# Performance work log

Hardware: AMD Instinct MI355X
Metric: run time of the kernel (lower is better)

The kernel has to match this reference:

```python
"""Two layers of a bidirectional hybrid encoder trunk, applied with the same weights to two request groups.

Inputs:
  x_prompt (BATCH, SEQ, D_MODEL), x_sample (DEC_BATCH, DEC_SEQ, D_MODEL): residual streams
  c_prompt (BATCH, D_MODEL), c_sample (DEC_BATCH, D_MODEL): per-sequence conditioning vectors
Outputs:
  (y_prompt (BATCH, SEQ, D_MODEL), y_sample (DEC_BATCH, DEC_SEQ, D_MODEL))

Layer pattern: even layers = [2-D neighbourhood attention | multi-scale pooling] as parallel head groups,
odd layers = [windowed GQA with sink | short gated conv] as parallel head groups; each followed by a SwiGLU FFN.
All sub-layers: RMSNorm pre-norm, adaLN shift/scale/gate from c, plain residual add. Final RMSNorm.
"""
import jax, jax.numpy as jnp
from jax import lax

D_MODEL = 1024
BATCH = 4
SEQ = 4096
DEPTH = 2
DEC_BATCH = 2
DEC_SEQ = 16384

HEAD_DIM = 64
MIX_WIDTH = D_MODEL
NA_HEADS = (MIX_WIDTH // 2) // HEAD_DIM
NA_WIDTH = NA_HEADS * HEAD_DIM
GRID_W = 64
NA_WIN_ROWS = 8
NA_WIN_COLS = 16
POOL_WIDTH = MIX_WIDTH - NA_WIDTH
POOL_WINDOWS = (2, 4, 8, 16)
POOL_GROUPS = len(POOL_WINDOWS)
POOL_GROUP_DIM = POOL_WIDTH // POOL_GROUPS
EVEN_IN = 3 * NA_WIDTH + POOL_WIDTH
SWA_HEADS = 8
SWA_KV_HEADS = 2
SWA_WIDTH = SWA_HEADS * HEAD_DIM
SWA_KV_WIDTH = SWA_KV_HEADS * HEAD_DIM
SWA_WINDOW = 128
SWA_BLOCK = 128
CONV_WIDTH = MIX_WIDTH - SWA_WIDTH
CONV_K = 3
ODD_IN = SWA_WIDTH + 2 * SWA_KV_WIDTH + 3 * CONV_WIDTH
D_FF = -(-(8 * D_MODEL) // (3 * 256)) * 256
ROPE_THETA = 10000.0
EPS = 1e-6
N_EVEN = (DEPTH + 1) // 2
N_ODD = DEPTH // 2


def _rmsnorm(x, g):
    xf = x.astype(jnp.float32)
    y = xf * lax.rsqrt(jnp.mean(xf * xf, axis=-1, keepdims=True) + EPS)
    return (y * g.astype(jnp.float32)).astype(x.dtype)


def _modulate(h, shift, scale):
    return h * (1 + scale[:, None, :]) + shift[:, None, :]


def _rope(x):
    L = x.shape[1]
    inv = 1.0 / (ROPE_THETA ** (jnp.arange(0, HEAD_DIM, 2, dtype=jnp.float32) / HEAD_DIM))
    ang = jnp.arange(L, dtype=jnp.float32)[:, None] * inv[None, :]
    cos = jnp.cos(ang)[None, :, None, :]
    sin = jnp.sin(ang)[None, :, None, :]
    x1, x2 = jnp.split(x.astype(jnp.float32), 2, axis=-1)
    out = jnp.concatenate([x1 * cos - x2 * sin, x1 * sin + x2 * cos], axis=-1)
    return out.astype(x.dtype)


def _neighbourhood_attention(q, k, v, rpb):
    B, L, H, Dh = q.shape
    rows = L // GRID_W
    wr = min(NA_WIN_ROWS, rows)
    r = jnp.arange(rows)
    row_start = jnp.clip(r - wr // 2, 0, rows - wr)
    key_rows = row_start[:, None] + jnp.arange(wr)[None, :]
    cq = jnp.arange(GRID_W)
    col_start = jnp.clip(cq - NA_WIN_COLS // 2, 0, GRID_W - NA_WIN_COLS)
    kc = jnp.arange(GRID_W)
    col_ok = (kc[None, :] >= col_start[:, None]) & (kc[None, :] < col_start[:, None] + NA_WIN_COLS)
    qg = q.reshape(B, rows, GRID_W, H, Dh)
    kg = k.reshape(B, rows, GRID_W, H, Dh)[:, key_rows]
    vg = v.reshape(B, rows, GRID_W, H, Dh)[:, key_rows]
    s = jnp.einsum('brqhd,brikhd->bhrqik', qg, kg).astype(jnp.float32) * (Dh ** -0.5)
    dr = key_rows - r[:, None] + (NA_WIN_ROWS - 1)
    dc = jnp.clip(kc[None, :] - cq[:, None], -(NA_WIN_COLS - 1), NA_WIN_COLS - 1) + (NA_WIN_COLS - 1)
    bias = rpb.astype(jnp.float32)[:, dr][..., dc]
    bias = bias.transpose(0, 1, 3, 2, 4)
    s = jnp.where(col_ok[None, None, None, :, None, :], s + bias[None], -jnp.inf)
    p = jax.nn.softmax(s.reshape(B, H, rows, GRID_W, wr * GRID_W), axis=-1)
    p = p.reshape(B, H, rows, GRID_W, wr, GRID_W).astype(v.dtype)
    out = jnp.einsum('bhrqik,brikhd->brqhd', p, vg)
    return out.reshape(B, L, H * Dh)


def _multiscale_pool(u, w_grp, scale):
    B, L, _ = u.shape
    ug = u.reshape(B, L, POOL_GROUPS, POOL_GROUP_DIM)
    cs = jnp.cumsum(ug.astype(jnp.float32), axis=1)
    cs = jnp.pad(cs, ((0, 0), (1, 0), (0, 0), (0, 0)))
    t = jnp.arange(L)
    pooled = []
    for g, w in enumerate(POOL_WINDOWS):
        lo = jnp.clip(t - w // 2, 0, L)
        hi = jnp.clip(t - w // 2 + w, 0, L)
        csg = cs[:, :, g]
        cnt = (hi - lo).astype(jnp.float32)[None, :, None]
        pooled.append((csg[:, hi] - csg[:, lo]) / cnt)
    mixed = jnp.stack(pooled, axis=2) - ug.astype(jnp.float32)
    y = jnp.einsum('blgc,gce->blge', mixed.astype(u.dtype), w_grp)
    return y.reshape(B, L, POOL_WIDTH) * scale


def _window_gqa_sink(q, k, v, sink):
    B, L, Hq, Dh = q.shape
    Hkv = k.shape[2]
    G = Hq // Hkv
    nb = L // SWA_BLOCK
    qb = q.reshape(B, nb, SWA_BLOCK, Hkv, G, Dh)
    pad = ((0, 0), (SWA_BLOCK, SWA_BLOCK), (0, 0), (0, 0))
    kp = jnp.pad(k, pad)
    vp = jnp.pad(v, pad)
    idx = jnp.arange(nb)[:, None] * SWA_BLOCK + jnp.arange(3 * SWA_BLOCK)[None, :]
    kb = kp[:, idx]
    vb = vp[:, idx]
    s = jnp.einsum('bnqhgd,bnkhd->bhgnqk', qb, kb).astype(jnp.float32) * (Dh ** -0.5)
    qpos = jnp.arange(nb)[:, None] * SWA_BLOCK + jnp.arange(SWA_BLOCK)[None, :]
    kpos = idx - SWA_BLOCK
    ok = (jnp.abs(qpos[:, :, None] - kpos[:, None, :]) <= SWA_WINDOW) & (kpos >= 0)[:, None, :] & (kpos < L)[:, None, :]
    s = jnp.where(ok[None, None, None], s, -jnp.inf)
    sink_l = sink.astype(jnp.float32).reshape(Hkv, G)[None, :, :, None, None, None]
    m = jnp.maximum(jnp.max(s, axis=-1, keepdims=True), sink_l)
    e = jnp.exp(s - m)
    p = e / (jnp.sum(e, axis=-1, keepdims=True) + jnp.exp(sink_l - m))
    out = jnp.einsum('bhgnqk,bnkhd->bnqhgd', p.astype(v.dtype), vb)
    return out.reshape(B, L, Hq * Dh)


def _gated_short_conv(bg, cg, xin, w, b):
    u = cg * xin
    L = u.shape[1]
    up = jnp.pad(u, ((0, 0), (CONV_K // 2, CONV_K // 2), (0, 0)))
    conv = b
    for j in range(CONV_K):
        conv = conv + up[:, j:j + L] * w[j]
    return bg * conv


def _even_mixer(h, w_in, rpb, pool_w, pool_scale, w_out):
    B, L, _ = h.shape
    z = h @ w_in
    q, k, v, u = jnp.split(z, [NA_WIDTH, 2 * NA_WIDTH, 3 * NA_WIDTH], axis=-1)
    shp = (B, L, NA_HEADS, HEAD_DIM)
    a = _neighbourhood_attention(q.reshape(shp), k.reshape(shp), v.reshape(shp), rpb)
    p = _multiscale_pool(u, pool_w, pool_scale)
    return jnp.concatenate([a, p], axis=-1) @ w_out


def _odd_mixer(h, w_in, sink, conv_w, conv_b, w_out):
    B, L, _ = h.shape
    z = h @ w_in
    s1 = SWA_WIDTH
    s2 = s1 + SWA_KV_WIDTH
    s3 = s2 + SWA_KV_WIDTH
    s4 = s3 + CONV_WIDTH
    s5 = s4 + CONV_WIDTH
    q, k, v, bg, cg, xin = jnp.split(z, [s1, s2, s3, s4, s5], axis=-1)
    q = _rope(q.reshape(B, L, SWA_HEADS, HEAD_DIM))
    k = _rope(k.reshape(B, L, SWA_KV_HEADS, HEAD_DIM))
    v = v.reshape(B, L, SWA_KV_HEADS, HEAD_DIM)
    a = _window_gqa_sink(q, k, v, sink)
    d = _gated_short_conv(bg, cg, xin, conv_w, conv_b)
    return jnp.concatenate([a, d], axis=-1) @ w_out


def _swiglu(h, w1, w3, w2):
    return (jax.nn.silu(h @ w1) * (h @ w3)) @ w2


def _trunk(x, c, ada_w, ada_b, norm_g, final_g, ffn_w1, ffn_w3, ffn_w2,
           even_w_in, na_rpb, pool_w, pool_scale, even_w_out,
           odd_w_in, swa_sink, conv_w, conv_b, odd_w_out):
    c_act = jax.nn.silu(c)
    for i in range(DEPTH):
        mod = c_act @ ada_w[i] + ada_b[i]
        sh1, sc1, g1, sh2, sc2, g2 = jnp.split(mod, 6, axis=-1)
        h = _modulate(_rmsnorm(x, norm_g[i, 0]), sh1, sc1)
        j = i // 2
        if i % 2 == 0:
            mix = _even_mixer(h, even_w_in[j], na_rpb[j], pool_w[j], pool_scale[j], even_w_out[j])
        else:
            mix = _odd_mixer(h, odd_w_in[j], swa_sink[j], conv_w[j], conv_b[j], odd_w_out[j])
        x = x + g1[:, None, :] * mix
        h = _modulate(_rmsnorm(x, norm_g[i, 1]), sh2, sc2)
        x = x + g2[:, None, :] * _swiglu(h, ffn_w1[i], ffn_w3[i], ffn_w2[i])
    return _rmsnorm(x, final_g)


def setup_inputs(seed: int = 0) -> dict:
    key = jax.random.key(seed)
    ks = jax.random.split(key, 24)
    f32 = jnp.float32
    n = lambda k, s: jax.random.normal(k, s, dtype=f32)
    D = D_MODEL
    return {
        "x_prompt": n(ks[0], (BATCH, SEQ, D)),
        "x_sample": n(ks[1], (DEC_BATCH, DEC_SEQ, D)),
        "c_prompt": n(ks[2], (BATCH, D)),
        "c_sample": n(ks[3], (DEC_BATCH, D)),
        "ada_w": n(ks[4], (DEPTH, D, 6 * D)) * (0.5 * D ** -0.5),
        "ada_b": n(ks[5], (DEPTH, 6 * D)) * 0.01,
        "norm_g": 1.0 + 0.01 * n(ks[6], (DEPTH, 2, D)),
        "final_g": 1.0 + 0.01 * n(ks[7], (D,)),
        "ffn_w1": n(ks[8], (DEPTH, D, D_FF)) * D ** -0.5,
        "ffn_w3": n(ks[9], (DEPTH, D, D_FF)) * D ** -0.5,
        "ffn_w2": n(ks[10], (DEPTH, D_FF, D)) * D_FF ** -0.5,
        "even_w_in": n(ks[11], (N_EVEN, D, EVEN_IN)) * D ** -0.5,
        "na_rpb": n(ks[12], (N_EVEN, NA_HEADS, 2 * NA_WIN_ROWS - 1, 2 * NA_WIN_COLS - 1)) * 0.1,
        "pool_w": n(ks[13], (N_EVEN, POOL_GROUPS, POOL_GROUP_DIM, POOL_GROUP_DIM)) * POOL_GROUP_DIM ** -0.5,
        "pool_scale": 1.0 + 0.02 * n(ks[14], (N_EVEN, POOL_WIDTH)),
        "even_w_out": n(ks[15], (N_EVEN, MIX_WIDTH, D)) * MIX_WIDTH ** -0.5,
        "odd_w_in": n(ks[16], (N_ODD, D, ODD_IN)) * D ** -0.5,
        "swa_sink": n(ks[17], (N_ODD, SWA_HEADS)) * 0.5,
        "conv_w": n(ks[18], (N_ODD, CONV_K, CONV_WIDTH)) * CONV_K ** -0.5,
        "conv_b": n(ks[19], (N_ODD, CONV_WIDTH)) * 0.01,
        "odd_w_out": n(ks[20], (N_ODD, MIX_WIDTH, D)) * MIX_WIDTH ** -0.5,
    }


def reference(x_prompt, x_sample, c_prompt, c_sample, ada_w, ada_b, norm_g, final_g,
              ffn_w1, ffn_w3, ffn_w2, even_w_in, na_rpb, pool_w, pool_scale, even_w_out,
              odd_w_in, swa_sink, conv_w, conv_b, odd_w_out):
    y_prompt = _trunk(x_prompt, c_prompt, ada_w, ada_b, norm_g, final_g, ffn_w1, ffn_w3, ffn_w2,
                      even_w_in, na_rpb, pool_w, pool_scale, even_w_out,
                      odd_w_in, swa_sink, conv_w, conv_b, odd_w_out)
    y_sample = _trunk(x_sample, c_sample, ada_w, ada_b, norm_g, final_g, ffn_w1, ffn_w3, ffn_w2,
                      even_w_in, na_rpb, pool_w, pool_scale, even_w_out,
                      odd_w_in, swa_sink, conv_w, conv_b, odd_w_out)
    return (y_prompt, y_sample)
```

## Files before the change

### kernel.hip

```cpp
#include <hip/hip_runtime.h>
#include <hip/hip_cooperative_groups.h>
#include <cstdio>
#include <cstdint>
namespace cg = cooperative_groups;
#define TID_TAB_OFF (143360 + 64)
__device__ __forceinline__ int hw_slot() { return (int)(__builtin_amdgcn_s_getreg((5 << 11) | 4) & 63u); }
__device__ __forceinline__ int my_lane() { unsigned z = 0u; asm volatile("" : "+v"(z)); return (int)__builtin_amdgcn_mbcnt_hi(~0u, __builtin_amdgcn_mbcnt_lo(~0u, z)); }
__device__ __forceinline__ int my_tid() {
    extern __shared__ __attribute__((aligned(16))) unsigned char lds_raw[];
    const volatile __attribute__((address_space(3))) int* tab = (const volatile __attribute__((address_space(3))) int*)((__attribute__((address_space(3))) unsigned char*)lds_raw + TID_TAB_OFF);
    const int w = __builtin_amdgcn_readfirstlane(tab[hw_slot()]); return w * 64 + my_lane();
}
namespace pg8 {
#define PG8_LAS __attribute__((address_space(3)))
typedef unsigned short bf16_t;
typedef short bf16x8 __attribute__((ext_vector_type(8)));
typedef float f32x4 __attribute__((ext_vector_type(4)));
typedef unsigned u32x4 __attribute__((ext_vector_type(4)));
constexpr int BM = 256, BK = 64, HALF = 128, HTB = HALF * BK * 2  , STAGE_BYTES = 8 * HTB, NXCD = 8, WGM = 8;

__host__ __device__ __forceinline__ int lds_byte(int r, int c) { const int st = (r >> 4) * 2 + (c >> 5), rr = r & 15, cc = c & 31, ob = rr * 64 + cc * 2; return st * 1024 + (ob ^ (((ob >> 9) & 1) << 5)); }
__host__ __device__ __forceinline__ void stage_rc(int b, int& R, int& C) { const int st = b / 1024, sb = b % 1024, swz = sb ^ (((sb >> 9) & 1) << 5); R = (st >> 1) * 16 + swz / 64; C = (st & 1) * 32 + (swz % 64) / 2; }
__host__ __device__ __forceinline__ int perm32(int rho) { const int n = rho >> 4, i = rho & 15; return 8 * (i >> 2) + 4 * n + (i & 3); }

struct Unit { int pm, pn; };
struct Gemm { const bf16_t* A; const bf16_t* Bt; int M, N, K; };

struct StaticOrder {
    int nM, nN, nwg, G, c;
    __host__ __device__ void init(int M, int N, int G_, int c_) { nM = M / BM; nN = N / BM; nwg = nM * nN; G = G_; c = c_; }
    __host__ __device__ bool next(int i, Unit& u) const {
        const long L = (long)i * G + c; if (L >= nwg) return false;
        int wgid = (int)L; { const int q = nwg / NXCD, r = nwg % NXCD, xcd = wgid % NXCD, off = wgid / NXCD; wgid = (xcd < r ? xcd * (q + 1) : r * (q + 1) + (xcd - r) * q) + off; }
        const int nig = WGM * nN, gid = wgid / nig, fm = gid * WGM, gsz = (nM - fm) < WGM ? (nM - fm) : WGM;
        u.pm = fm + ((wgid % nig) % gsz); u.pn = (wgid % nig) / gsz; return true;
    }
    __device__ __forceinline__ void a_ready(const Unit&) const {}
    __device__ __forceinline__ void done(const Unit&) const {}
};

typedef float f32x2_t __attribute__((ext_vector_type(2))); typedef __bf16 bf16x2_t __attribute__((ext_vector_type(2)));
__device__ __forceinline__ unsigned cvt_pk_bf16(float lo, float hi) { f32x2_t v = {lo, hi}; bf16x2_t b = __builtin_convertvector(v, bf16x2_t); return __builtin_bit_cast(unsigned, b); }

__device__ __forceinline__ int epi_batch(int rbase) { return rbase < 16384 ? (rbase >> 12) : 4 + ((rbase - 16384) >> 14); }
struct EpiBf16R {
    static constexpr bool PERM = true, AFTER_DRAIN = false;
    bf16_t* O; int ldc; int rope_cols; const float* cosT; const float* sinT; const float* ssq; const float* sw; int swld;
    __device__ __forceinline__ void operator()(const f32x4 (&acc)[2][2][4][2], const Unit& u, int wr, int wc, int fr, int fq) const {
        const int row0 = u.pm * BM + wr * 64 + fr; const int col0 = u.pn * BM + wc * 32 + 8 * fq;
        const float* swp = sw + (size_t)epi_batch(u.pm * BM) * swld + col0;
        f32x4 swv[2][2]; float sq[8];
#pragma unroll
        for (int bj = 0; bj < 2; ++bj) { swv[bj][0] = *(const f32x4*)(swp + bj * HALF); swv[bj][1] = *(const f32x4*)(swp + bj * HALF + 4); }
#pragma unroll
        for (int rg = 0; rg < 8; ++rg) sq[rg] = ssq[row0 + (rg >> 2) * HALF + (rg & 3) * 16];
        const bool rope0 = col0 < rope_cols, rope1 = col0 + HALF < rope_cols;
        const int i0 = (col0 & 63) >> 1;
        f32x4 tb[2][2];
#define EPI_TBL(buf, rg) do { const int row_ = row0 + ((rg) >> 2) * HALF + ((rg) & 3) * 16; const size_t po_ = (size_t)(row_ & (row_ < 16384 ? 4095 : 16383)) * 32 + i0; \
            tb[buf][0] = *(const f32x4*)(cosT + po_); tb[buf][1] = *(const f32x4*)(sinT + po_); } while (0)
        if (rope0) EPI_TBL(0, 0);
        asm volatile("" ::: "memory");
#pragma unroll
        for (int rg = 0; rg < 8; ++rg) { const int ai = rg >> 2, m = rg & 3; const int row = row0 + ai * HALF + m * 16; bf16_t* rowp = O + (size_t)row * ldc + col0;
            if (rope0 && rg < 7) { if ((rg & 1) == 0) EPI_TBL(1, rg + 1); else EPI_TBL(0, rg + 1); }
            asm volatile("" ::: "memory");
            const float rstd = __builtin_amdgcn_rsqf(sq[rg] * (1.0f / 1024.0f) + 1e-6f);
#pragma unroll
            for (int bj = 0; bj < 2; ++bj) { f32x4 v0 = acc[ai][bj][m][0] * rstd + swv[bj][0], v1 = acc[ai][bj][m][1] * rstd + swv[bj][1];
                if (bj == 0 ? rope0 : rope1) { const f32x4 cs = tb[rg & 1][0], sn = tb[rg & 1][1];
                    f32x4 w0, w1;
                    w0[0] = v0[0] * cs[0] - v0[1] * sn[0]; w0[1] = v0[0] * sn[0] + v0[1] * cs[0];
                    w0[2] = v0[2] * cs[1] - v0[3] * sn[1]; w0[3] = v0[2] * sn[1] + v0[3] * cs[1];
                    w1[0] = v1[0] * cs[2] - v1[1] * sn[2]; w1[1] = v1[0] * sn[2] + v1[1] * cs[2];
                    w1[2] = v1[2] * cs[3] - v1[3] * sn[3]; w1[3] = v1[2] * sn[3] + v1[3] * cs[3];
                    v0 = w0; v1 = w1; }
                u32x4 w; w.x = cvt_pk_bf16(v0[0], v0[1]); w.y = cvt_pk_bf16(v0[2], v0[3]); w.z = cvt_pk_bf16(v1[0], v1[1]); w.w = cvt_pk_bf16(v1[2], v1[3]);
                *(u32x4*)(rowp + bj * HALF) = w; } }
#undef EPI_TBL
    }
};
__device__ __forceinline__ float silu_f(float x) { return x * __builtin_amdgcn_rcpf(1.0f + __builtin_amdgcn_exp2f(-1.4426950408889634f * x)); }
struct EpiSwiGLU {
    static constexpr bool PERM = true, AFTER_DRAIN = false;
    bf16_t* O; int ldc; const float* ssq; const float* sw;
    __device__ __forceinline__ void operator()(const f32x4 (&acc)[2][2][4][2], const Unit& u, int wr, int wc, int fr, int fq) const {
        const int row0 = u.pm * BM + wr * 64 + fr; const int col0 = u.pn * HALF + wc * 32 + 8 * fq;
        const float* swp = sw + (size_t)epi_batch(u.pm * BM) * 5632 + u.pn * BM + wc * 32 + 8 * fq;
        const f32x4 sg0 = *(const f32x4*)(swp), sg1 = *(const f32x4*)(swp + 4), su0 = *(const f32x4*)(swp + HALF), su1 = *(const f32x4*)(swp + HALF + 4);
        float sq[8];
#pragma unroll
        for (int rg = 0; rg < 8; ++rg) sq[rg] = ssq[row0 + (rg >> 2) * HALF + (rg & 3) * 16];
        asm volatile("" ::: "memory");
#pragma unroll
        for (int rg = 0; rg < 8; ++rg) { const int ai = rg >> 2, m = rg & 3; const int row = row0 + ai * HALF + m * 16; bf16_t* rowp = O + (size_t)row * ldc + col0;
                const float rstd = __builtin_amdgcn_rsqf(sq[rg] * (1.0f / 1024.0f) + 1e-6f);
                const f32x4 g0 = acc[ai][0][m][0] * rstd + sg0, g1 = acc[ai][0][m][1] * rstd + sg1, u0 = acc[ai][1][m][0] * rstd + su0, u1 = acc[ai][1][m][1] * rstd + su1;
                u32x4 w; w.x = cvt_pk_bf16(silu_f(g0[0]) * u0[0], silu_f(g0[1]) * u0[1]); w.y = cvt_pk_bf16(silu_f(g0[2]) * u0[2], silu_f(g0[3]) * u0[3]);
                w.z = cvt_pk_bf16(silu_f(g1[0]) * u1[0], silu_f(g1[1]) * u1[1]); w.w = cvt_pk_bf16(silu_f(g1[2]) * u1[2], silu_f(g1[3]) * u1[3]);
                *(u32x4*)rowp = w; }
    }
};
template <bool FUSE> struct EpiRes {
    static constexpr bool PERM = false, AFTER_DRAIN = false;
    const float* srcA; const float* srcB; float* out; const float* gate;
    float* ssqn; const float* gpn; bf16_t* xg;
    __device__ __forceinline__ void operator()(const f32x4 (&acc)[2][2][4][2], const Unit& u, int wr, int wc, int fr, int fq) const {
        const int rbase = u.pm * BM; const int row0 = rbase + wr * 64 + fr, col0 = u.pn * BM + wc * 32 + 4 * fq;
        const int b = epi_batch(rbase);
        const float* src = rbase < 16384 ? srcA : srcB - (size_t)16384 * 1024;
        const float* g = gate + (size_t)b * 6144 + col0; const float* gp = gpn + (size_t)b * 1024 + col0;
        const unsigned ob0 = (unsigned)(row0 * 1024 + col0) * 4u;
        const char* srcb = (const char*)src; char* outb = (char*)out; char* xgb = (char*)xg;
        f32x4 pre[2][8], gv[2], gpv[2]; float s2[4] = {0.f, 0.f, 0.f, 0.f};
#define EPI_RO(ai, m, co) (ob0 + (unsigned)(((ai) * HALF + (m) * 16) * 1024 + (co)) * 4u)
#define EPI_LD(buf, k) do { const int ai_ = (k) >> 1, cb_ = ((k) & 1) * HALF; \
            _Pragma("unroll") for (int n = 0; n < 2; ++n) { gv[n] = *(const f32x4*)(g + cb_ + n * 16); if (FUSE) gpv[n] = *(const f32x4*)(gp + cb_ + n * 16); } \
            _Pragma("unroll") for (int m = 0; m < 4; ++m) _Pragma("unroll") for (int n = 0; n < 2; ++n) pre[buf][m * 2 + n] = *(const f32x4*)(srcb + EPI_RO(ai_, m, cb_ + n * 16)); } while (0)
        EPI_LD(0, 0);
        asm volatile("" ::: "memory");
#pragma unroll
        for (int k = 0; k < 4; ++k) { const int ai = k >> 1, bj = k & 1, cb = bj * HALF;
#pragma unroll
            for (int m = 0; m < 4; ++m)
#pragma unroll
                for (int n = 0; n < 2; ++n) { const f32x4 o = pre[k & 1][m * 2 + n] + gv[n] * acc[ai][bj][m][n]; pre[k & 1][m * 2 + n] = o;
                    if (FUSE) s2[m] += (o[0] * o[0] + o[1] * o[1]) + (o[2] * o[2] + o[3] * o[3]); }
            const f32x4 gpc0 = gpv[0], gpc1 = gpv[1];
            if (k < 3) { if ((k & 1) == 0) EPI_LD(1, k + 1); else EPI_LD(0, k + 1); }
            asm volatile("" ::: "memory");
#pragma unroll
            for (int m = 0; m < 4; ++m)
#pragma unroll
                for (int n = 0; n < 2; ++n) { const unsigned ob = EPI_RO(ai, m, cb + n * 16); const f32x4 o = pre[k & 1][m * 2 + n];
                    *(f32x4*)(outb + ob) = o;
                    if (FUSE) { const f32x4 y = o * (n == 0 ? gpc0 : gpc1); *(unsigned long long*)(xgb + (ob >> 1)) = (unsigned long long)cvt_pk_bf16(y[0], y[1]) | ((unsigned long long)cvt_pk_bf16(y[2], y[3]) << 32); } }
            if (FUSE && bj == 1) {
#pragma unroll
                for (int m = 0; m < 4; ++m) { float t = s2[m]; s2[m] = 0.f; t += __shfl_xor(t, 16); t += __shfl_xor(t, 32); if (fq == 0) __hip_atomic_fetch_add(ssqn + row0 + ai * HALF + m * 16, t, __ATOMIC_RELAXED, __HIP_MEMORY_SCOPE_AGENT); } }
        }
#undef EPI_LD
#undef EPI_RO
    }
};

template <class Epi, class Sched, bool ALIGN_EPI = false, bool SP2 = false>
__device__ __forceinline__ void gemm_phase(PG8_LAS unsigned char* lds, const Gemm g, const Sched& S, const Epi& E) {
    int tid_ = my_tid(); asm volatile("" : "+v"(tid_));
    const int tid = tid_, wid = __builtin_amdgcn_readfirstlane(tid >> 6), lane = tid & 63, wr = wid >> 2, wc = wid & 3, fr = lane & 15, fq = lane >> 4;
    const int K = g.K, nt = K / BK;
    unsigned voffA[2], voffB[2];
#pragma unroll
    for (int i = 0; i < 2; ++i) { int R, C; stage_rc(tid * 16 + i * 8192, R, C); const int Rb = Epi::PERM ? ((R & ~31) + perm32(R & 31)) : R;
        voffA[i] = (unsigned)(R * K + C) * 2u; voffB[i] = (unsigned)(Rb * K + C) * 2u; }
    const size_t kstep = (size_t)(BK * 2);
    const size_t hstep = (size_t)HALF * K * 2;
    const size_t tstep = 2 * hstep;
    const unsigned ldsw = (unsigned)wid * 1024u;
    const int aoff = lds_byte(wr * 64 + fr, fq * 8), boff = lds_byte(wc * 32 + fr, fq * 8);
#define PG8_SA(b, h) (((b) * 2 + (h)) * HTB)
#define PG8_SB(b, h) ((4 + (b) * 2 + (h)) * HTB)
#define PG8_STAGE(bufoff, gbase, voff) do { _Pragma("unroll") for (int _i = 0; _i < 2; ++_i) \
        __builtin_amdgcn_global_load_lds((const unsigned*)((const char*)(gbase) + (voff)[_i]), (PG8_LAS unsigned*)(lds + (bufoff) + ldsw + _i * 8192), 16, 0, 0); } while (0)
#define PG8_LDA(dst, b, h) do { _Pragma("unroll") for (int m = 0; m < 4; ++m) _Pragma("unroll") for (int k = 0; k < 2; ++k) dst[m][k] = *(const PG8_LAS bf16x8*)(lds + PG8_SA(b, h) + aoff + m * 2048 + k * 1024); } while (0)
#define PG8_LDB(dst, b, h) do { _Pragma("unroll") for (int n = 0; n < 2; ++n) _Pragma("unroll") for (int k = 0; k < 2; ++k) dst[n][k] = *(const PG8_LAS bf16x8*)(lds + PG8_SB(b, h) + boff + n * 2048 + k * 1024); } while (0)
#define PG8_MMA(ai, bj, At, Bt) do { __builtin_amdgcn_s_setprio(1); _Pragma("unroll") for (int m = 0; m < 4; ++m) _Pragma("unroll") for (int n = 0; n < 2; ++n) _Pragma("unroll") for (int k = 0; k < 2; ++k) \
        acc[ai][bj][m][n] = __builtin_amdgcn_mfma_f32_16x16x32_bf16(Bt[n][k], At[m][k], acc[ai][bj][m][n], 0, 0, 0); __builtin_amdgcn_s_setprio(0); } while (0)
#define PG8_WAIT_V(n) asm volatile("s_waitcnt vmcnt(" #n ")" ::: "memory")
#define PG8_WAIT_L(n) asm volatile("s_waitcnt lgkmcnt(" #n ")" ::: "memory")
#define PG8_BAR __builtin_amdgcn_s_barrier()
#define PG8_SCHED __builtin_amdgcn_sched_barrier(0)
    Unit cur, nxt; int ui = 0;
    if (!S.next(0, cur)) return;
    f32x4 acc[2][2][4][2];
#pragma unroll
    for (int a = 0; a < 2; ++a)
#pragma unroll
        for (int b = 0; b < 2; ++b)
#pragma unroll
            for (int m = 0; m < 4; ++m)
#pragma unroll
                for (int n = 0; n < 2; ++n) acc[a][b][m][n] = (f32x4){0.f, 0.f, 0.f, 0.f};
    bf16x8 At[4][2], B0[2][2], B1[2][2];
    const char* cA = (const char*)g.A + (size_t)cur.pm * tstep; const char* cB = (const char*)g.Bt + (size_t)cur.pn * tstep;
    S.a_ready(cur);
    if constexpr (SP2) {
        PG8_STAGE(PG8_SB(0, 0), cB, voffB); PG8_STAGE(PG8_SB(0, 1), cB + hstep, voffB); PG8_STAGE(PG8_SA(0, 0), cA, voffA); PG8_STAGE(PG8_SA(0, 1), cA + hstep, voffA);
        if (wr == 1) PG8_BAR;
        PG8_WAIT_V(2); PG8_BAR;
        PG8_STAGE(PG8_SB(1, 0), cB + kstep, voffB); PG8_STAGE(PG8_SA(1, 0), cA + kstep, voffA); PG8_STAGE(PG8_SB(1, 1), cB + hstep + kstep, voffB);
        PG8_WAIT_V(6); PG8_BAR;
    } else {
        PG8_STAGE(PG8_SB(0, 0), cB, voffB); PG8_STAGE(PG8_SA(0, 0), cA, voffA); PG8_STAGE(PG8_SB(0, 1), cB + hstep, voffB); PG8_STAGE(PG8_SA(0, 1), cA + hstep, voffA);
        if (wr == 1) PG8_BAR;
        PG8_WAIT_V(4); PG8_BAR;
        PG8_STAGE(PG8_SB(1, 0), cB + kstep, voffB); PG8_STAGE(PG8_SA(1, 0), cA + kstep, voffA); PG8_STAGE(PG8_SB(1, 1), cB + hstep + kstep, voffB);
        PG8_WAIT_V(6); PG8_BAR;
    }
    for (;;) {
        const bool has_next = S.next(ui + 1, nxt);
        const char* nA = has_next ? (const char*)g.A + (size_t)nxt.pm * tstep : cA; const char* nB = has_next ? (const char*)g.Bt + (size_t)nxt.pn * tstep : cB;
        for (int t = 0; t < nt; t += 2) {
            const bool last = (t == nt - 2);
            const char* a1 = cA + (size_t)(t + 1) * kstep;
            const char* a2 = last ? nA : cA + (size_t)(t + 2) * kstep; const char* b2 = last ? nB : cB + (size_t)(t + 2) * kstep;
            const char* a3 = a2 + kstep; const char* b3 = b2 + kstep;
            if (last && has_next) S.a_ready(nxt);
            if constexpr (SP2) {
            PG8_LDB(B0, 0, 0); PG8_LDB(B1, 0, 1); PG8_SCHED; PG8_LDA(At, 0, 0); PG8_STAGE(PG8_SA(1, 1), a1 + hstep, voffA);
            PG8_WAIT_V(8); PG8_WAIT_L(0); PG8_BAR; PG8_MMA(0, 0, At, B0); PG8_MMA(0, 1, At, B1); PG8_BAR; PG8_SCHED;
            PG8_LDA(At, 0, 1); PG8_STAGE(PG8_SB(0, 0), b2, voffB); PG8_STAGE(PG8_SB(0, 1), b2 + hstep, voffB); PG8_STAGE(PG8_SA(0, 0), a2, voffA);
            PG8_WAIT_V(8); PG8_WAIT_L(0); PG8_BAR; PG8_MMA(1, 0, At, B0); PG8_MMA(1, 1, At, B1); PG8_BAR; PG8_SCHED;
            PG8_LDB(B0, 1, 0); PG8_LDB(B1, 1, 1); PG8_SCHED; PG8_LDA(At, 1, 0); PG8_STAGE(PG8_SA(0, 1), a2 + hstep, voffA);
            PG8_WAIT_V(8); PG8_WAIT_L(0); PG8_BAR; PG8_MMA(0, 0, At, B0); PG8_MMA(0, 1, At, B1); PG8_BAR; PG8_SCHED;
            PG8_LDA(At, 1, 1); PG8_STAGE(PG8_SB(1, 0), b3, voffB); PG8_STAGE(PG8_SB(1, 1), b3 + hstep, voffB); PG8_STAGE(PG8_SA(1, 0), a3, voffA);
            PG8_WAIT_V(8); PG8_WAIT_L(0); PG8_BAR; PG8_MMA(1, 0, At, B0); PG8_MMA(1, 1, At, B1); PG8_BAR; PG8_SCHED;
            } else {
            PG8_LDB(B0, 0, 0); PG8_SCHED; PG8_LDA(At, 0, 0); PG8_STAGE(PG8_SA(1, 1), a1 + hstep, voffA);
            PG8_WAIT_L(8); PG8_BAR; PG8_WAIT_L(0); PG8_MMA(0, 0, At, B0); PG8_BAR; PG8_SCHED;
            PG8_LDB(B1, 0, 1); PG8_STAGE(PG8_SB(0, 0), b2, voffB);
            PG8_BAR; PG8_WAIT_L(0); PG8_MMA(0, 1, At, B1); PG8_BAR;
            PG8_LDA(At, 0, 1); PG8_STAGE(PG8_SA(0, 0), a2, voffA);
            PG8_BAR; PG8_WAIT_L(0); PG8_MMA(1, 0, At, B0); PG8_BAR; PG8_SCHED;
            PG8_STAGE(PG8_SB(0, 1), b2 + hstep, voffB);
            PG8_WAIT_V(6); PG8_BAR; PG8_MMA(1, 1, At, B1); PG8_BAR;
            PG8_LDB(B0, 1, 0); PG8_SCHED; PG8_LDA(At, 1, 0); PG8_STAGE(PG8_SA(0, 1), a2 + hstep, voffA);
            PG8_WAIT_L(8); PG8_BAR; PG8_WAIT_L(0); PG8_MMA(0, 0, At, B0); PG8_BAR; PG8_SCHED;
            PG8_LDB(B1, 1, 1); PG8_STAGE(PG8_SB(1, 0), b3, voffB);
            PG8_BAR; PG8_WAIT_L(0); PG8_MMA(0, 1, At, B1); PG8_BAR;
            PG8_LDA(At, 1, 1); PG8_STAGE(PG8_SA(1, 0), a3, voffA);
            PG8_BAR; PG8_WAIT_L(0); PG8_MMA(1, 0, At, B0); PG8_BAR; PG8_SCHED;
            PG8_STAGE(PG8_SB(1, 1), b3 + hstep, voffB);
            PG8_WAIT_V(6); PG8_BAR; PG8_MMA(1, 1, At, B1); PG8_BAR;
            }
        }
        if constexpr (ALIGN_EPI) { if (wr == 0) PG8_BAR; }
        if constexpr (!Epi::AFTER_DRAIN) { E(acc, cur, wr, wc, fr, fq); S.done(cur); }
        if (!has_next) break;
#pragma unroll
        for (int a = 0; a < 2; ++a)
#pragma unroll
            for (int b = 0; b < 2; ++b)
#pragma unroll
                for (int m = 0; m < 4; ++m)
#pragma unroll
                    for (int n = 0; n < 2; ++n) acc[a][b][m][n] = (f32x4){0.f, 0.f, 0.f, 0.f};
        cur = nxt; cA = nA; cB = nB; ++ui;
        if constexpr (ALIGN_EPI) { if (wr == 1) PG8_BAR; }
    }
    PG8_WAIT_V(0);
    if constexpr (!ALIGN_EPI) { if (wr == 0) PG8_BAR; }
    PG8_BAR;
    if constexpr (Epi::AFTER_DRAIN) { E.fused(acc, cur, wr, wc, fr, fq, lds, wid, lane); S.done(cur); }
#undef PG8_SA
#undef PG8_SB
#undef PG8_STAGE
#undef PG8_LDA
#undef PG8_LDB
#undef PG8_MMA
#undef PG8_WAIT_V
#undef PG8_WAIT_L
#undef PG8_BAR
#undef PG8_SCHED
}
}

constexpr int D = 1024, TP = 16384, TS = 32768, T = TP + TS, LP = 4096, LS = 16384, NB = 6, DFF = 2816;
constexpr int EVEN_IN = 2048, ODD_IN = 2304;
constexpr float EPS = 1e-6f, LOG2E = 1.4426950408889634f;
constexpr int NWAVES = 8, GRID = 256;
constexpr size_t MiB = 1u << 20;
constexpr size_t WS_MOD = 0;
constexpr size_t WS_CTL = 512 * 1024;
constexpr size_t WS_COS = 1 * MiB, WS_SIN = 3 * MiB;
constexpr size_t WS_WINE = 6 * MiB;
constexpr size_t WS_WOE = 10 * MiB;
constexpr size_t WS_WINO = 12 * MiB;
constexpr size_t WS_WOO = 17 * MiB;
constexpr size_t WS_W13 = 19 * MiB;
constexpr size_t WS_W2 = 41 * MiB;
constexpr size_t WS_PW = 52 * MiB;
constexpr size_t WS_HA = 54 * MiB;
constexpr size_t WS_ZR = 150 * MiB;
constexpr size_t WS_H2 = 414 * MiB;
constexpr size_t WS_END = 510 * MiB;
constexpr size_t WS_GP = 640 * 1024;
constexpr size_t WS_SWIN = 5 * MiB;
constexpr size_t WS_SWUP = 5 * MiB + 128 * 1024;
constexpr size_t WS_S = 53 * MiB;
constexpr int LDS_BYTES = 147456;

#define LAS __attribute__((address_space(3)))
typedef unsigned short bf16;
typedef unsigned v4u __attribute__((ext_vector_type(4)));
typedef unsigned v2u __attribute__((ext_vector_type(2)));
typedef float f32x4 __attribute__((ext_vector_type(4)));
typedef float f32x16 __attribute__((ext_vector_type(16)));
typedef short bf16x8 __attribute__((ext_vector_type(8)));
typedef short s16x4 __attribute__((ext_vector_type(4)));
#define LDS_WAIT() asm volatile("s_waitcnt lgkmcnt(0)" ::: "memory")
__device__ __forceinline__ unsigned f2bf(float f) { unsigned u = __builtin_bit_cast(unsigned, f); return (u + 0x7fffu + ((u >> 16) & 1u)) >> 16; }
__device__ __forceinline__ unsigned pk2(float lo, float hi) { return f2bf(lo) | (f2bf(hi) << 16); }
__device__ __forceinline__ float bflo(unsigned w) { return __builtin_bit_cast(float, w << 16); }
__device__ __forceinline__ float bfhi(unsigned w) { return __builtin_bit_cast(float, w & 0xffff0000u); }
__device__ __forceinline__ float wave_sum(float v) {
#pragma unroll
    for (int o = 1; o < 64; o <<= 1) v += __shfl_xor(v, o);
    return v;
}
__device__ __forceinline__ int crow(int r, int hi) { return (r & 3) + 8 * (r >> 2) + 4 * hi; }

struct Args {
    const float *x_p, *x_s, *c_p, *c_s, *ada_w, *ada_b, *norm_g, *final_g, *w1, *w3, *w2, *even_w_in, *rpb, *pool_w, *pool_scale, *even_w_out,
                *odd_w_in, *sink, *conv_w, *conv_b, *odd_w_out;
    float* out; unsigned char* ws;
};

template <class RowMap>
__device__ __forceinline__ void p0_transpose_item(const float* W, int K, int N, bf16* WT, LAS float* scr, int item, int lane, RowMap rowmap) {
    const int nblk = N / 32, kb = item / nblk, nb = item % nblk, k0 = 64 * kb, n0 = 32 * nb;
#pragma unroll 8
    for (int i = 0; i < 32; ++i) { const int kk = 2 * i + (lane >> 5); scr[kk * 33 + (lane & 31)] = W[(size_t)(k0 + kk) * N + n0 + (lane & 31)]; }
    LDS_WAIT(); asm volatile("" ::: "memory");
    const int c = lane & 7;
#pragma unroll
    for (int j = 0; j < 4; ++j) { const int n = (lane >> 3) + 8 * j; const LAS float* s = scr + (8 * c) * 33 + n;
        v4u o; o.x = pk2(s[0 * 33], s[1 * 33]); o.y = pk2(s[2 * 33], s[3 * 33]); o.z = pk2(s[4 * 33], s[5 * 33]); o.w = pk2(s[6 * 33], s[7 * 33]);
        *(v4u*)(WT + (size_t)rowmap(n0 + n) * K + k0 + 8 * c) = o; }
    LDS_WAIT(); asm volatile("" ::: "memory");
}
struct MapId { __device__ __forceinline__ int operator()(int n) const { return n; } };
struct MapRope { __device__ __forceinline__ int operator()(int n) const { if (n >= 640) return n; const int d = n & 63; return (n & ~63) + ((d & 31) << 1) + (d >> 5); } };
struct MapW1 { __device__ __forceinline__ int operator()(int n) const { return ((n >> 7) << 8) + (n & 127); } };
struct MapW3 { __device__ __forceinline__ int operator()(int n) const { return ((n >> 7) << 8) + 128 + (n & 127); } };

__device__ __forceinline__ int batch_of(int row) { return row < TP ? (row >> 12) : 4 + ((row - TP) >> 14); }

__device__ __forceinline__ void norm_row(const float* xrow, const float* gam, const float* sc, bf16* orow, float* sq, int lane) {
    const f32x4* xr = (const f32x4*)xrow + lane;
    f32x4 v[4]; float s = 0.f;
#pragma unroll
    for (int j = 0; j < 4; ++j) { v[j] = xr[64 * j]; s += (v[j].x * v[j].x + v[j].y * v[j].y) + (v[j].z * v[j].z + v[j].w * v[j].w); }
    s = wave_sum(s); if (lane == 0) *sq = s;
    unsigned long long* o8 = (unsigned long long*)orow + lane;
#pragma unroll
    for (int j = 0; j < 4; ++j) { const f32x4 g = ((const f32x4*)gam)[lane + 64 * j], a = ((const f32x4*)sc)[lane + 64 * j];
        const f32x4 y = v[j] * g * (a + 1.0f);
        o8[64 * j] = (unsigned long long)pk2(y.x, y.y) | ((unsigned long long)pk2(y.z, y.w) << 32); }
}
__device__ __forceinline__ void p1_phase(const Args& A, LAS unsigned char* lds, int tid, int lane, int wave, int G) {
    const float* mod = (const float*)(A.ws + WS_MOD);
    float* GP = (float*)(A.ws + WS_GP);
    for (int i = blockIdx.x * NWAVES * 64 + tid; i < 4 * NB * D; i += G * NWAVES * 64) { const int sidx = i / (NB * D), b = (i / D) % NB, k = i & 1023; const int l = sidx >> 1, wh = sidx & 1;
        GP[i] = A.norm_g[sidx * D + k] * (1.0f + mod[((size_t)l * NB + b) * 6144 + wh * 3072 + 1024 + k]); }
    LAS float* shv = (LAS float*)lds;
    LAS float* part = (LAS float*)(lds + 24576);
    float* SWin = (float*)(A.ws + WS_SWIN); float* SWup = (float*)(A.ws + WS_SWUP);
    for (int cb = blockIdx.x; cb < 244; cb += G) {
        const float* W; int N, n0, l, wh, kind; int r = cb;
        if (r < 32) { kind = 0; l = 0; wh = 0; W = A.even_w_in; N = EVEN_IN; n0 = r * 64; }
        else if (r < 68) { r -= 32; kind = 1; l = 1; wh = 0; W = A.odd_w_in; N = ODD_IN; n0 = r * 64; }
        else { r -= 68; const int q = r / 44; l = q >> 1; kind = 2 + (q & 1); wh = 1; W = (kind == 2 ? A.w1 : A.w3) + (size_t)l * D * DFF; N = DFF; n0 = (r % 44) * 64; }
        __syncthreads();
        for (int i = tid; i < NB * D; i += NWAVES * 64) { const int b = i >> 10, k = i & 1023; shv[i] = mod[((size_t)l * NB + b) * 6144 + wh * 3072 + k]; }
        __syncthreads();
        const int n = n0 + lane; const float* w = W + n; float acc[NB] = {0.f, 0.f, 0.f, 0.f, 0.f, 0.f}; const int k0 = wave * 128;
#pragma unroll 16
        for (int k = 0; k < 128; ++k) { const float wv = w[(size_t)(k0 + k) * N];
#pragma unroll
            for (int b = 0; b < NB; ++b) acc[b] += shv[b * D + k0 + k] * wv; }
#pragma unroll
        for (int b = 0; b < NB; ++b) part[(wave * NB + b) * 64 + lane] = acc[b];
        __syncthreads();
        if (wave < NB) { float sm = 0.f;
#pragma unroll
            for (int w8 = 0; w8 < NWAVES; ++w8) sm += part[(w8 * NB + wave) * 64 + lane];
            const int nn = kind == 1 ? MapRope()(n) : (kind == 2 ? MapW1()(n) : (kind == 3 ? MapW3()(n) : n));
            float* dst = kind < 2 ? SWin + ((size_t)l * NB + wave) * ODD_IN : SWup + ((size_t)l * NB + wave) * 5632; dst[nn] = sm; }
    }
    __syncthreads();
    const int gw = blockIdx.x * NWAVES + wave, NGW = G * NWAVES;
    bf16* H = (bf16*)(A.ws + WS_HA); float* S0 = (float*)(A.ws + WS_S);
    for (int m = gw; m < T; m += NGW) {
        const int b = batch_of(m); const float* xrow = m < TP ? A.x_p + (size_t)m * D : A.x_s + (size_t)(m - TP) * D;
        norm_row(xrow, A.norm_g, mod + (size_t)b * 6144 + 1024, H + (size_t)m * D, S0 + m, lane);
    }
}

#define MFMA32(a, b, c) __builtin_amdgcn_mfma_f32_32x32x16_bf16((a), (b), (c), 0, 0, 0)
struct KVFrag { bf16x8 kf[4]; v4u vld[4]; };
__device__ __forceinline__ void flash_load(KVFrag& f, const bf16* Kp, const bf16* Vp, int ldz, int lane) {
    const int r32 = lane & 31, hi = lane >> 5;
#pragma unroll
    for (int ds = 0; ds < 4; ++ds) f.kf[ds] = *(const bf16x8*)(Kp + (size_t)r32 * ldz + 16 * ds + 8 * hi);
#pragma unroll
    for (int i = 0; i < 4; ++i) f.vld[i] = *(const v4u*)(Vp + (size_t)((lane >> 3) + 8 * i) * ldz + (lane & 7) * 8);
    asm volatile("" ::: "memory");
}
template <class SF>
__device__ __forceinline__ void flash_compute(const KVFrag& f, LAS unsigned char* vt, const bf16x8 (&qf)[4], float& m, float& l, f32x16 (&o)[2], int lane, const SF& sf) {
    const int hi = lane >> 5;
    f32x16 p = {};
#pragma unroll
    for (int ds = 0; ds < 4; ++ds) p = MFMA32(f.kf[ds], qf[ds], p);
#pragma unroll
    for (int i = 0; i < 4; ++i) *(LAS v4u*)(vt + ((lane >> 3) + 8 * i) * 128 + (lane & 7) * 16) = f.vld[i];
    float mx = -INFINITY;
#pragma unroll
    for (int r = 0; r < 16; ++r) { p[r] = sf(p[r], r); mx = fmaxf(mx, p[r]); }
    mx = fmaxf(mx, __shfl_xor(mx, 32));
    const float mnew = fmaxf(m, mx);
    if (__builtin_amdgcn_ballot_w64(mnew > m) != 0ull) {
        const float alpha = __builtin_amdgcn_exp2f(m - mnew); l *= alpha;
#pragma unroll
        for (int r = 0; r < 16; ++r) { o[0][r] *= alpha; o[1][r] *= alpha; }
        m = mnew;
    }
    float rs = 0.f;
#pragma unroll
    for (int r = 0; r < 16; ++r) { p[r] = __builtin_amdgcn_exp2f(p[r] - m); rs += p[r]; }
    l += rs;
    bf16x8 pb[2];
#pragma unroll
    for (int s = 0; s < 2; ++s) { v4u w; w.x = pg8::cvt_pk_bf16(p[8 * s], p[8 * s + 1]); w.y = pg8::cvt_pk_bf16(p[8 * s + 2], p[8 * s + 3]); w.z = pg8::cvt_pk_bf16(p[8 * s + 4], p[8 * s + 5]); w.w = pg8::cvt_pk_bf16(p[8 * s + 6], p[8 * s + 7]); pb[s] = __builtin_bit_cast(bf16x8, w); }
    LDS_WAIT();
    const int i16 = lane & 15, q4 = i16 >> 2, p4 = i16 & 3, blk = (lane >> 4) & 1;
#pragma unroll
    for (int dh = 0; dh < 2; ++dh)
#pragma unroll
        for (int s = 0; s < 2; ++s) {
            const LAS unsigned char* a0 = vt + (16 * s + 4 * hi + q4) * 128 + (32 * dh + 16 * blk) * 2 + 8 * p4;
            const s16x4 lo = __builtin_bit_cast(s16x4, __builtin_amdgcn_ds_read_tr16_b64_v4i16((LAS s16x4*)a0));
            const s16x4 hh = __builtin_bit_cast(s16x4, __builtin_amdgcn_ds_read_tr16_b64_v4i16((LAS s16x4*)(a0 + 8 * 128)));
            const bf16x8 vf = __builtin_shufflevector(lo, hh, 0, 1, 2, 3, 4, 5, 6, 7);
            o[dh] = MFMA32(vf, pb[s], o[dh]);
        }
    LDS_WAIT();
}
struct FState { float m, l; f32x16 o[2]; };
template <class SF>
__device__ __forceinline__ bf16x8 flash_softmax(f32x16& p, FState& st, const SF& sf, bf16x8& pb1) {
    float mx = -INFINITY;
#pragma unroll
    for (int r = 0; r < 16; ++r) { p[r] = sf(p[r], r); mx = fmaxf(mx, p[r]); }
    mx = fmaxf(mx, __shfl_xor(mx, 32));
    const float mnew = fmaxf(st.m, mx);
    if (__builtin_amdgcn_ballot_w64(mnew > st.m) != 0ull) {
        const float alpha = __builtin_amdgcn_exp2f(st.m - mnew); st.l *= alpha;
#pragma unroll
        for (int r = 0; r < 16; ++r) { st.o[0][r] *= alpha; st.o[1][r] *= alpha; }
        st.m = mnew;
    }
    float rs = 0.f;
#pragma unroll
    for (int r = 0; r < 16; ++r) { p[r] = __builtin_amdgcn_exp2f(p[r] - st.m); rs += p[r]; }
    st.l += rs;
    v4u w0, w1;
    w0.x = pg8::cvt_pk_bf16(p[0], p[1]); w0.y = pg8::cvt_pk_bf16(p[2], p[3]); w0.z = pg8::cvt_pk_bf16(p[4], p[5]); w0.w = pg8::cvt_pk_bf16(p[6], p[7]);
    w1.x = pg8::cvt_pk_bf16(p[8], p[9]); w1.y = pg8::cvt_pk_bf16(p[10], p[11]); w1.z = pg8::cvt_pk_bf16(p[12], p[13]); w1.w = pg8::cvt_pk_bf16(p[14], p[15]);
    pb1 = __builtin_bit_cast(bf16x8, w1); return __builtin_bit_cast(bf16x8, w0);
}
template <class SFA, class SFB>
__device__ __forceinline__ void flash_compute2(KVFrag& f, bool has_next, const bf16* nK, const bf16* nV, int ldz, LAS unsigned char* vt, const bf16x8 (&qa)[4], const bf16x8 (&qb)[4],
                                               FState& sa, FState& sb, int lane, const SFA& sfa, const SFB& sfb) {
    const int hi = lane >> 5;
    f32x16 pa = {}, pbv = {};
#pragma unroll
    for (int ds = 0; ds < 4; ++ds) { pa = MFMA32(f.kf[ds], qa[ds], pa); pbv = MFMA32(f.kf[ds], qb[ds], pbv); }
#pragma unroll
    for (int i = 0; i < 4; ++i) *(LAS v4u*)(vt + ((lane >> 3) + 8 * i) * 128 + (lane & 7) * 16) = f.vld[i];
    if (has_next) flash_load(f, nK, nV, ldz, lane);
    bf16x8 a0, a1, b0, b1;
    a0 = flash_softmax(pa, sa, sfa, a1);
    b0 = flash_softmax(pbv, sb, sfb, b1);
    LDS_WAIT();
    const int i16 = lane & 15, q4 = i16 >> 2, p4 = i16 & 3, blk = (lane >> 4) & 1;
#pragma unroll
    for (int dh = 0; dh < 2; ++dh)
#pragma unroll
        for (int s = 0; s < 2; ++s) {
            const LAS unsigned char* a_ = vt + (16 * s + 4 * hi + q4) * 128 + (32 * dh + 16 * blk) * 2 + 8 * p4;
            const s16x4 lo = __builtin_bit_cast(s16x4, __builtin_amdgcn_ds_read_tr16_b64_v4i16((LAS s16x4*)a_));
            const s16x4 hh = __builtin_bit_cast(s16x4, __builtin_amdgcn_ds_read_tr16_b64_v4i16((LAS s16x4*)(a_ + 8 * 128)));
            const bf16x8 vf = __builtin_shufflevector(lo, hh, 0, 1, 2, 3, 4, 5, 6, 7);
            sa.o[dh] = MFMA32(vf, s == 0 ? a0 : a1, sa.o[dh]);
            sb.o[dh] = MFMA32(vf, s == 0 ? b0 : b1, sb.o[dh]);
        }
    LDS_WAIT();
}
__device__ __forceinline__ void flash_store(bf16* orow, const f32x16 (&o)[2], float l, int lane) {
    const int hi = lane >> 5; const float inv = 1.0f / (l + __shfl_xor(l, 32));
#pragma unroll
    for (int dh = 0; dh < 2; ++dh)
#pragma unroll
        for (int g = 0; g < 4; ++g) { v2u w; w.x = pk2(o[dh][4 * g] * inv, o[dh][4 * g + 1] * inv); w.y = pk2(o[dh][4 * g + 2] * inv, o[dh][4 * g + 3] * inv);
            *(v2u*)(orow + 32 * dh + 8 * g + 4 * hi) = w; }
}

__device__ __forceinline__ void p0_phase(const Args& A, LAS unsigned char* lds, int tid, int lane, int wave, int G) {
    float* mod = (float*)(A.ws + WS_MOD);
    {
        LAS float* cact = (LAS float*)lds;
        LAS float* part = (LAS float*)(lds + 24576);
        for (int i = tid; i < NB * D; i += NWAVES * 64) { const int b = i >> 10, k = i & 1023; const float c = b < 4 ? A.c_p[b * D + k] : A.c_s[(b - 4) * D + k]; cact[i] = c / (1.0f + __expf(-c)); }
        __syncthreads();
        for (int cb = blockIdx.x; cb < 2 * 6144 / 64; cb += G) {
            const int layer = cb / 96, j = (cb % 96) * 64 + lane; const float* w = A.ada_w + (size_t)layer * D * 6144 + j;
            float acc[NB] = {0.f, 0.f, 0.f, 0.f, 0.f, 0.f};
            const int k0 = wave * 128;
#pragma unroll 16
            for (int k = 0; k < 128; ++k) { const float wv = w[(size_t)(k0 + k) * 6144];
#pragma unroll
                for (int b = 0; b < NB; ++b) acc[b] += cact[b * D + k0 + k] * wv; }
#pragma unroll
            for (int b = 0; b < NB; ++b) part[(wave * NB + b) * 64 + lane] = acc[b];
            __syncthreads();
            if (wave < NB) { float s = A.ada_b[layer * 6144 + j];
#pragma unroll
                for (int w8 = 0; w8 < NWAVES; ++w8) s += part[(w8 * NB + wave) * 64 + lane];
                mod[((size_t)layer * NB + wave) * 6144 + j] = s; }
            __syncthreads();
        }
    }
    const int gw = blockIdx.x * NWAVES + wave, NGW = G * NWAVES;
    { float* S = (float*)(A.ws + WS_S) + T; for (int i = blockIdx.x * NWAVES * 64 + tid; i < 3 * T; i += G * NWAVES * 64) S[i] = 0.f; }
    {
        float* cosT = (float*)(A.ws + WS_COS); float* sinT = (float*)(A.ws + WS_SIN);
        for (int i = blockIdx.x * NWAVES * 64 + tid; i < 16384 * 32; i += G * NWAVES * 64) {
            const int pos = i >> 5, k = i & 31; const float inv = 1.0f / powf(10000.0f, (float)(2 * k) / 64.0f); const float ang = (float)pos * inv;
            double s, c; sincos((double)ang, &s, &c); cosT[i] = (float)c; sinT[i] = (float)s; }
    }
    {
        LAS float* scr = (LAS float*)(lds + 65536 + wave * 8704);
        constexpr int I_WINE = 16 * 64, I_WO = 16 * 32, I_WINO = 16 * 72, I_W1 = 16 * 88, I_W2 = 44 * 32, I_PW = 2 * 4;
        constexpr int NITEMS = I_WINE + 2 * I_WO + I_WINO + 4 * I_W1 + 2 * I_W2 + 4 * I_PW;
        bf16* ws16 = (bf16*)A.ws;
        for (int it = gw; it < NITEMS; it += NGW) {
            int r = it;
            if (r < I_WINE) { p0_transpose_item(A.even_w_in, D, EVEN_IN, (bf16*)(A.ws + WS_WINE), scr, r, lane, MapId()); continue; } r -= I_WINE;
            if (r < I_WO) { p0_transpose_item(A.even_w_out, D, D, (bf16*)(A.ws + WS_WOE), scr, r, lane, MapId()); continue; } r -= I_WO;
            if (r < I_WO) { p0_transpose_item(A.odd_w_out, D, D, (bf16*)(A.ws + WS_WOO), scr, r, lane, MapId()); continue; } r -= I_WO;
            if (r < I_WINO) { p0_transpose_item(A.odd_w_in, D, ODD_IN, (bf16*)(A.ws + WS_WINO), scr, r, lane, MapRope()); continue; } r -= I_WINO;
            if (r < 2 * I_W1) { const int l = r / I_W1; p0_transpose_item(A.w1 + (size_t)l * D * DFF, D, DFF, (bf16*)(A.ws + WS_W13) + (size_t)l * 5632 * D, scr, r % I_W1, lane, MapW1()); continue; } r -= 2 * I_W1;
            if (r < 2 * I_W1) { const int l = r / I_W1; p0_transpose_item(A.w3 + (size_t)l * D * DFF, D, DFF, (bf16*)(A.ws + WS_W13) + (size_t)l * 5632 * D, scr, r % I_W1, lane, MapW3()); continue; } r -= 2 * I_W1;
            if (r < 2 * I_W2) { const int l = r / I_W2; p0_transpose_item(A.w2 + (size_t)l * DFF * D, DFF, D, (bf16*)(A.ws + WS_W2) + (size_t)l * D * DFF, scr, r % I_W2, lane, MapId()); continue; } r -= 2 * I_W2;
            { const int g = r / I_PW; p0_transpose_item(A.pool_w + (size_t)g * 128 * 128, 128, 128, (bf16*)(A.ws + WS_PW) + (size_t)g * 128 * 128, scr, r % I_PW, lane, MapId()); }
        }
        (void)ws16;
    }
}

struct SfNA { const LAS float* rp; bool rowok; int cq, cs, kc0, hi;
    __device__ __forceinline__ float operator()(float p, int r) const { const int kc = kc0 + crow(r, hi); const bool ok = rowok && (kc >= cs) && (kc < cs + 16); int dc = kc - cq + 15; dc = dc < 0 ? 0 : (dc > 30 ? 30 : dc);
        return ok ? p * (0.125f * LOG2E) + rp[dc] : -INFINITY; } };
__device__ __forceinline__ void even_mixer_phase(const Args& A, LAS unsigned char* lds, int tid, int lane, int wave, int G) {
    const bf16* Z = (const bf16*)(A.ws + WS_ZR); bf16* AO = (bf16*)(A.ws + WS_HA);
    LAS float* rpb = (LAS float*)lds;
    for (int i = tid; i < 8 * 15 * 31; i += NWAVES * 64) rpb[i] = A.rpb[i] * LOG2E;
    __syncthreads();
    LAS unsigned char* vt = lds + 16384 + wave * 4096;
    const int gw = blockIdx.x * NWAVES + wave, NGW = G * NWAVES; const int r32 = lane & 31, hi = lane >> 5;
    constexpr int NTT = T / 32;
    constexpr int NQT = T / 64;
#pragma unroll 1
    for (int it = gw; it < NQT * 8; it += NGW) {
        const int hh = it / NQT, tt = it % NQT;
        int sb, rows, rem; if (tt < 256) { sb = (tt >> 6) * LP; rows = 64; rem = tt & 63; } else { const int t2 = tt - 256; sb = TP + (t2 >> 8) * LS; rows = 256; rem = t2 & 255; }
        const int r0 = (rem >> 2) * 4, c0 = (rem & 3) * 16;
        const int rqa = r0 + (r32 >> 4), rqb = rqa + 2, cq = c0 + (r32 & 15); int cs = cq - 8; cs = cs < 0 ? 0 : (cs > 48 ? 48 : cs);
        int rsa = rqa - 4; rsa = rsa < 0 ? 0 : (rsa > rows - 8 ? rows - 8 : rsa); int rsb = rqb - 4; rsb = rsb < 0 ? 0 : (rsb > rows - 8 ? rows - 8 : rsb);
        int rs0 = r0 - 4; rs0 = rs0 < 0 ? 0 : (rs0 > rows - 8 ? rows - 8 : rs0); int rs3 = r0 - 1; rs3 = rs3 < 0 ? 0 : (rs3 > rows - 8 ? rows - 8 : rs3);
        const int nkr = rs3 + 8 - rs0;
        int kc0 = c0 - 8; kc0 = kc0 < 0 ? 0 : (kc0 > 32 ? 32 : kc0);
        const size_t qta = (size_t)sb + rqa * 64 + cq, qtb = qta + 128;
        bf16x8 qa[4], qb[4];
#pragma unroll
        for (int ds = 0; ds < 4; ++ds) { qa[ds] = *(const bf16x8*)(Z + qta * EVEN_IN + hh * 64 + 16 * ds + 8 * hi); qb[ds] = *(const bf16x8*)(Z + qtb * EVEN_IN + hh * 64 + 16 * ds + 8 * hi); }
        FState sa, sbs; sa.m = -1e30f; sa.l = 0.f; sa.o[0] = f32x16{}; sa.o[1] = f32x16{}; sbs.m = -1e30f; sbs.l = 0.f; sbs.o[0] = f32x16{}; sbs.o[1] = f32x16{};
        const bf16* kbase = Z + ((size_t)sb + rs0 * 64 + kc0) * EVEN_IN + 512 + hh * 64;
        KVFrag f;
        flash_load(f, kbase, kbase + 512, EVEN_IN, lane);
#pragma unroll 1
        for (int i = 0; i < nkr; ++i) {
            const int kr = rs0 + i; const bf16* nk = kbase + (size_t)(i + 1) * 64 * EVEN_IN;
            int dra = kr - rqa + 7; dra = dra < 0 ? 0 : (dra > 14 ? 14 : dra); int drb = kr - rqb + 7; drb = drb < 0 ? 0 : (drb > 14 ? 14 : drb);
            SfNA sfa{rpb + (hh * 15 + dra) * 31, kr >= rsa && kr < rsa + 8, cq, cs, kc0, hi}, sfb{rpb + (hh * 15 + drb) * 31, kr >= rsb && kr < rsb + 8, cq, cs, kc0, hi};
            flash_compute2(f, i + 1 < nkr, nk, nk + 512, EVEN_IN, vt, qa, qb, sa, sbs, lane, sfa, sfb);
        }
        flash_store(AO + qta * D + hh * 64, sa.o, sa.l, lane);
        flash_store(AO + qtb * D + hh * 64, sbs.o, sbs.l, lane);
    }
    const bf16* PW = (const bf16*)(A.ws + WS_PW);
#pragma unroll 1
    for (int it = gw; it < NTT * 4; it += NGW) {
        const int g = it / NTT, tt = it % NTT, t0 = tt * 32, w = 2 << g, half = w >> 1;
        const int L = t0 < TP ? LP : LS, pos0 = t0 & (L - 1), sb = t0 - pos0, pos = pos0 + r32;
        const int lo = pos - half < 0 ? 0 : pos - half, hiw = pos + half > L ? L : pos + half; const float rc = 1.0f / (float)(hiw - lo);
        const bf16* ub = Z + 1536 + g * 128 + 8 * hi;
        float sm[8][8];
#pragma unroll
        for (int ks = 0; ks < 8; ++ks)
#pragma unroll
            for (int e = 0; e < 8; ++e) sm[ks][e] = 0.f;
#pragma unroll 2
        for (int j = 0; j < w; ++j) { int tp = pos - half + j; const float wt = (tp >= 0 && tp < L) ? 1.0f : 0.0f; tp = tp < 0 ? 0 : (tp >= L ? L - 1 : tp);
            const bf16* up = ub + (size_t)(sb + tp) * EVEN_IN;
            v4u v[8];
#pragma unroll
            for (int ks = 0; ks < 8; ++ks) v[ks] = *(const v4u*)(up + 16 * ks);
#pragma unroll
            for (int ks = 0; ks < 8; ++ks) { sm[ks][0] += wt * bflo(v[ks].x); sm[ks][1] += wt * bfhi(v[ks].x); sm[ks][2] += wt * bflo(v[ks].y); sm[ks][3] += wt * bfhi(v[ks].y);
                sm[ks][4] += wt * bflo(v[ks].z); sm[ks][5] += wt * bfhi(v[ks].z); sm[ks][6] += wt * bflo(v[ks].w); sm[ks][7] += wt * bfhi(v[ks].w); } }
        bf16x8 bfr[8];
        { const bf16* up = ub + (size_t)(sb + pos) * EVEN_IN;
#pragma unroll
          for (int ks = 0; ks < 8; ++ks) { const v4u u = *(const v4u*)(up + 16 * ks);
            v4u mx; mx.x = pg8::cvt_pk_bf16(sm[ks][0] * rc - bflo(u.x), sm[ks][1] * rc - bfhi(u.x)); mx.y = pg8::cvt_pk_bf16(sm[ks][2] * rc - bflo(u.y), sm[ks][3] * rc - bfhi(u.y));
            mx.z = pg8::cvt_pk_bf16(sm[ks][4] * rc - bflo(u.z), sm[ks][5] * rc - bfhi(u.z)); mx.w = pg8::cvt_pk_bf16(sm[ks][6] * rc - bflo(u.w), sm[ks][7] * rc - bfhi(u.w));
            bfr[ks] = __builtin_bit_cast(bf16x8, mx); } }
#pragma unroll
        for (int et = 0; et < 4; ++et) { f32x16 acc = {};
#pragma unroll
            for (int ks = 0; ks < 8; ++ks) { const bf16x8 af = *(const bf16x8*)(PW + (size_t)g * 16384 + (size_t)(32 * et + r32) * 128 + 16 * ks + 8 * hi); acc = MFMA32(af, bfr[ks], acc); }
            bf16* orow = AO + (size_t)(t0 + r32) * D + 512 + g * 128 + 32 * et; const float* scl = A.pool_scale + g * 128 + 32 * et;
#pragma unroll
            for (int q = 0; q < 4; ++q) { const f32x4 sv = *(const f32x4*)(scl + 8 * q + 4 * hi); v2u wv; wv.x = pg8::cvt_pk_bf16(acc[4 * q] * sv.x, acc[4 * q + 1] * sv.y); wv.y = pg8::cvt_pk_bf16(acc[4 * q + 2] * sv.z, acc[4 * q + 3] * sv.w);
                *(v2u*)(orow + 8 * q + 4 * hi) = wv; } }
    }
}

struct SfSWA { int mode, qi, hi;
    __device__ __forceinline__ float operator()(float p, int r) const { const int ki = crow(r, hi); const bool ok = mode == 0 || (mode < 0 ? ki >= qi : ki <= qi); return ok ? p * (0.125f * LOG2E) : -INFINITY; } };
__device__ __forceinline__ void odd_mixer_phase(const Args& A, LAS unsigned char* lds, int tid, int lane, int wave, int G) {
    const bf16* Z = (const bf16*)(A.ws + WS_ZR); bf16* AO = (bf16*)(A.ws + WS_HA);
    LAS unsigned char* vt = lds + 16384 + wave * 4096;
    const int gw = blockIdx.x * NWAVES + wave, NGW = G * NWAVES; const int r32 = lane & 31, hi = lane >> 5;
    constexpr int NTT = T / 32;
#pragma unroll 1
    for (int it = gw; it < NTT * 4; it += NGW) {
        const int hp = it / NTT, tt = it % NTT, t0 = tt * 32, hq = hp * 2, kvh = hp >> 1;
        const int L = t0 < TP ? LP : LS, pos0 = t0 & (L - 1), sb = t0 - pos0;
        bf16x8 qa[4], qb[4];
#pragma unroll
        for (int ds = 0; ds < 4; ++ds) { qa[ds] = *(const bf16x8*)(Z + (size_t)(t0 + r32) * ODD_IN + hq * 64 + 16 * ds + 8 * hi); qb[ds] = *(const bf16x8*)(Z + (size_t)(t0 + r32) * ODD_IN + hq * 64 + 64 + 16 * ds + 8 * hi); }
        FState sa, sbs; sa.m = A.sink[hq] * LOG2E; sa.l = hi == 0 ? 1.0f : 0.0f; sa.o[0] = f32x16{}; sa.o[1] = f32x16{};
        sbs.m = A.sink[hq + 1] * LOG2E; sbs.l = hi == 0 ? 1.0f : 0.0f; sbs.o[0] = f32x16{}; sbs.o[1] = f32x16{};
        int jlo = -(pos0 >> 5); jlo = jlo < -4 ? -4 : jlo; int jhi = (L - 32 - pos0) >> 5; jhi = jhi > 4 ? 4 : jhi;
        const bf16* kbase = Z + ((size_t)sb + pos0) * ODD_IN + 512 + kvh * 64;
        KVFrag f;
        flash_load(f, kbase + (ptrdiff_t)jlo * 32 * ODD_IN, kbase + (ptrdiff_t)jlo * 32 * ODD_IN + 128, ODD_IN, lane);
#pragma unroll 1
        for (int jt = jlo; jt <= jhi; ++jt) {
            const bf16* nk = kbase + (ptrdiff_t)(jt + 1) * 32 * ODD_IN;
            SfSWA sf{jt == -4 ? -1 : (jt == 4 ? 1 : 0), r32, hi};
            flash_compute2(f, jt < jhi, nk, nk + 128, ODD_IN, vt, qa, qb, sa, sbs, lane, sf, sf);
        }
        flash_store(AO + (size_t)(t0 + r32) * D + hq * 64, sa.o, sa.l, lane);
        flash_store(AO + (size_t)(t0 + r32) * D + hq * 64 + 64, sbs.o, sbs.l, lane);
    }
    {
        const int c = (tid & 63) * 8;
        float wt[3][8], bs[8];
#pragma unroll
        for (int j = 0; j < 3; ++j) { const f32x4 w0 = *(const f32x4*)(A.conv_w + j * 512 + c), w1 = *(const f32x4*)(A.conv_w + j * 512 + c + 4);
            wt[j][0] = w0.x; wt[j][1] = w0.y; wt[j][2] = w0.z; wt[j][3] = w0.w; wt[j][4] = w1.x; wt[j][5] = w1.y; wt[j][6] = w1.z; wt[j][7] = w1.w; }
        { const f32x4 b0 = *(const f32x4*)(A.conv_b + c), b1 = *(const f32x4*)(A.conv_b + c + 4); bs[0] = b0.x; bs[1] = b0.y; bs[2] = b0.z; bs[3] = b0.w; bs[4] = b1.x; bs[5] = b1.y; bs[6] = b1.z; bs[7] = b1.w; }
        const int tstride = (G * NWAVES * 64) >> 6;
#pragma unroll 2
        for (int t = (blockIdx.x * NWAVES * 64 + tid) >> 6; t < T; t += tstride) {
            const int L = t < TP ? LP : LS, pos = t & (L - 1);
            const bf16* zr = Z + (size_t)t * ODD_IN + c; const v4u bg = *(const v4u*)(zr + 768);
            const int dm = pos > 0 ? -1 : 0, dp = pos < L - 1 ? 1 : 0; const float fm = pos > 0 ? 1.f : 0.f, fp = pos < L - 1 ? 1.f : 0.f;
            const v4u cg0 = *(const v4u*)(zr + (ptrdiff_t)dm * ODD_IN + 1280), x0 = *(const v4u*)(zr + (ptrdiff_t)dm * ODD_IN + 1792);
            const v4u cg1 = *(const v4u*)(zr + 1280), x1 = *(const v4u*)(zr + 1792);
            const v4u cg2 = *(const v4u*)(zr + (ptrdiff_t)dp * ODD_IN + 1280), x2 = *(const v4u*)(zr + (ptrdiff_t)dp * ODD_IN + 1792);
            float cv[8];
#define CONV_E(e, lohi, comp) cv[e] = bs[e] + fm * wt[0][e] * (lohi(cg0.comp) * lohi(x0.comp)) + wt[1][e] * (lohi(cg1.comp) * lohi(x1.comp)) + fp * wt[2][e] * (lohi(cg2.comp) * lohi(x2.comp))
            CONV_E(0, bflo, x); CONV_E(1, bfhi, x); CONV_E(2, bflo, y); CONV_E(3, bfhi, y); CONV_E(4, bflo, z); CONV_E(5, bfhi, z); CONV_E(6, bflo, w); CONV_E(7, bfhi, w);
#undef CONV_E
            v4u o; o.x = pg8::cvt_pk_bf16(bflo(bg.x) * cv[0], bfhi(bg.x) * cv[1]); o.y = pg8::cvt_pk_bf16(bflo(bg.y) * cv[2], bfhi(bg.y) * cv[3]);
            o.z = pg8::cvt_pk_bf16(bflo(bg.z) * cv[4], bfhi(bg.z) * cv[5]); o.w = pg8::cvt_pk_bf16(bflo(bg.w) * cv[6], bfhi(bg.w) * cv[7]);
            *(v4u*)(AO + (size_t)t * D + 512 + c) = o;
        }
    }
}

#define XB_TMO      128
#define XB_XCNT(j)  (256  + 64 * (j))
#define XB_XSUB(j)  (1280 + 64 * (j))
#define XB_XGEN(j)  (2304 + 64 * (j))
#define XB_TOP      3328
#define XB_TOPGEN   3392
#define XCD_BAR_WORDS 3456
#define XB_SPIN_CAP (1u << 18)

__device__ __forceinline__ unsigned xb_ld(unsigned* p)              { return __hip_atomic_load(p, __ATOMIC_RELAXED, __HIP_MEMORY_SCOPE_AGENT); }
__device__ __forceinline__ unsigned xb_add(unsigned* p, unsigned v) { return __hip_atomic_fetch_add(p, v, __ATOMIC_RELAXED, __HIP_MEMORY_SCOPE_AGENT); }
__device__ __forceinline__ unsigned xb_xcc_id() { return (unsigned)__builtin_amdgcn_s_getreg((3 << 11) | 20) & 0xFu; }
#define XB_SPIN(cond, bar) do { unsigned _sp = 0; while (cond) { __builtin_amdgcn_s_sleep(1); \
    if ((++_sp & 255u) == 0u) { if (xb_ld(&(bar)[XB_TMO])) break; if (_sp > XB_SPIN_CAP) { atomicAdd(&(bar)[XB_TMO], 1u); break; } } } } while (0)

struct XcdBarrier {
    unsigned* bar; unsigned x;
    volatile LAS unsigned* st;
};

__device__ __forceinline__ XcdBarrier xcd_barrier_post(unsigned* bar, volatile LAS unsigned* st) {
    XcdBarrier b; b.bar = bar; b.x = xb_xcc_id(); b.st = st;
    if (my_tid() == 0) (void)xb_add(&bar[XB_XCNT(b.x)], 1u);
    return b;
}
__device__ __forceinline__ void xcd_barrier_complete(unsigned* bar, unsigned x, unsigned& nloc, unsigned& nx) {
    const unsigned G = gridDim.x * gridDim.y * gridDim.z;
    unsigned sum, cnt, mine, sp = 0u;
    for (;;) {
        sum = 0u; cnt = 0u; mine = 0u;
#pragma unroll
        for (unsigned j = 0; j < 16; ++j) { const unsigned c = xb_ld(&bar[XB_XCNT(j)]); sum += c; cnt += (c > 0u) ? 1u : 0u; mine = (j == x) ? c : mine; }
        if (sum == G) break;
        __builtin_amdgcn_s_sleep(1);
        if ((++sp & 255u) == 0u) { if (xb_ld(&bar[XB_TMO])) break; if (sp > XB_SPIN_CAP) { atomicAdd(&bar[XB_TMO], 1u); break; } }
    }
    nloc = mine > 0u ? mine : 1u; nx = cnt > 0u ? cnt : 1u;
}

__device__ __forceinline__ void xcd_barrier(const XcdBarrier& b) {
    asm volatile("s_waitcnt vmcnt(0)" ::: "memory");
    __syncthreads();
    if (my_tid() == 0) {
        unsigned* bar = b.bar;
        __builtin_amdgcn_s_waitcnt(0);
        unsigned nloc = b.st[0], nx = b.st[1];
        if (nloc == 0u) { xcd_barrier_complete(bar, b.x, nloc, nx); b.st[0] = nloc; b.st[1] = nx; }
        const unsigned old = xb_add(&bar[XB_XSUB(b.x)], 1u);
        const unsigned gen = old / nloc;
        if (old + 1u == (gen + 1u) * nloc) {
            __builtin_amdgcn_fence(__ATOMIC_RELEASE, "agent");
            asm volatile("s_waitcnt vmcnt(0)" ::: "memory");
            const unsigned og = xb_add(&bar[XB_TOP], 1u);
            const unsigned tg = og / nx;
            if (og + 1u == (tg + 1u) * nx) xb_add(&bar[XB_TOPGEN], 1u);
            else XB_SPIN(xb_ld(&bar[XB_TOPGEN]) == tg, bar);
            __builtin_amdgcn_fence(__ATOMIC_ACQUIRE, "agent");
            xb_add(&bar[XB_XGEN(b.x)], 1u);
            asm volatile("s_waitcnt vmcnt(0)" ::: "memory");
        } else {
            XB_SPIN(xb_ld(&bar[XB_XGEN(b.x)]) == gen, bar);
            __builtin_amdgcn_fence(__ATOMIC_ACQUIRE, "agent");
            asm volatile("s_waitcnt vmcnt(0)" ::: "memory");
        }
    }
    __syncthreads();
}

typedef const __attribute__((address_space(4))) Args* CArgsPtr;
__device__ __forceinline__ CArgsPtr args_ptr() { CArgsPtr p = (CArgsPtr)__builtin_amdgcn_kernarg_segment_ptr(); asm volatile("" : "+s"(p)); return p; }
#if defined(__HIP_DEVICE_COMPILE__)
#define ARGS() Args A; __builtin_memcpy(&A, (const __attribute__((address_space(4))) void*)args_ptr(), sizeof(Args))
#else
#define ARGS() const Args A = Akern
#endif
#define TIDS() int tid = my_tid(); asm volatile("" : "+v"(tid)); const int lane = tid & 63, wave = __builtin_amdgcn_readfirstlane(tid >> 6); (void)lane; (void)wave
#define GRID_BAR() do { CArgsPtr ap_ = args_ptr(); XcdBarrier xb_; xb_.bar = (unsigned*)(ap_->ws + WS_CTL); xb_.x = xb_xcc_id(); xb_.st = (volatile LAS unsigned*)(lds + 143360); xcd_barrier(xb_); } while (0)
__global__ void __launch_bounds__(NWAVES * 64, 2) hybrid_fwd(Args Akern) {
    extern __shared__ __attribute__((aligned(16))) unsigned char lds_raw[];
    LAS unsigned char* lds = (LAS unsigned char*)lds_raw;
    constexpr int G = GRID;
    { const int t0_ = threadIdx.x; if ((t0_ & 63) == 0) ((volatile LAS int*)(lds + TID_TAB_OFF))[hw_slot()] = t0_ >> 6; __syncthreads(); }
    { ARGS(); TIDS(); p0_phase(A, lds, tid, lane, wave, G);
      unsigned* bw = (unsigned*)(A.ws + WS_CTL); if (blockIdx.x == 0) for (int i = tid; i < XCD_BAR_WORDS; i += NWAVES * 64) __hip_atomic_store(bw + i, 0u, __ATOMIC_RELAXED, __HIP_MEMORY_SCOPE_AGENT);
      volatile LAS unsigned* bst = (volatile LAS unsigned*)(lds + 143360);
      if (tid < 2) bst[tid] = 0u;
      cg::this_grid().sync();
      (void)xcd_barrier_post((unsigned*)(A.ws + WS_CTL), bst); }
    { ARGS(); TIDS(); p1_phase(A, lds, tid, lane, wave, G); }
    GRID_BAR();
#pragma unroll 1
    for (int layer = 0; layer < 2; ++layer) {
        {
            ARGS(); const int N = layer == 0 ? EVEN_IN : ODD_IN;
            pg8::Gemm g{(const bf16*)(A.ws + WS_HA), (const bf16*)(A.ws + (layer == 0 ? WS_WINE : WS_WINO)), T, N, D}; pg8::StaticOrder S; S.init(T, N, G, (int)blockIdx.x);
            pg8::EpiBf16R E{(bf16*)(A.ws + WS_ZR), N, layer == 0 ? 0 : 640, (const float*)(A.ws + WS_COS), (const float*)(A.ws + WS_SIN), (const float*)(A.ws + WS_S) + (size_t)(layer * 2) * T, (const float*)(A.ws + WS_SWIN) + (size_t)layer * NB * ODD_IN, ODD_IN};
            pg8::gemm_phase<pg8::EpiBf16R, pg8::StaticOrder, true, true>(lds, g, S, E);
        }
        GRID_BAR();
        { ARGS(); TIDS(); if (layer == 0) even_mixer_phase(A, lds, tid, lane, wave, G); else odd_mixer_phase(A, lds, tid, lane, wave, G); }
        GRID_BAR();
        {
            ARGS(); float* const X = A.out; const float* srcA = layer == 0 ? A.x_p : X; const float* srcB = layer == 0 ? A.x_s : X + (size_t)TP * D;
            pg8::Gemm g{(const bf16*)(A.ws + WS_HA), (const bf16*)(A.ws + (layer == 0 ? WS_WOE : WS_WOO)), T, D, D}; pg8::StaticOrder S; S.init(T, D, G, (int)blockIdx.x);
            pg8::EpiRes<true> E{srcA, srcB, X, (const float*)(A.ws + WS_MOD) + (size_t)layer * NB * 6144 + 2048, (float*)(A.ws + WS_S) + (size_t)(layer * 2 + 1) * T, (const float*)(A.ws + WS_GP) + (size_t)(layer * 2 + 1) * NB * D, (bf16*)(A.ws + WS_H2)};
            pg8::gemm_phase<pg8::EpiRes<true>, pg8::StaticOrder, true, true>(lds, g, S, E);
        }
        GRID_BAR();
        {
            ARGS();
            pg8::Gemm g{(const bf16*)(A.ws + WS_H2), (const bf16*)(A.ws + WS_W13) + (size_t)layer * 5632 * D, T, 5632, D}; pg8::StaticOrder S; S.init(T, 5632, G, (int)blockIdx.x);
            pg8::EpiSwiGLU E{(bf16*)(A.ws + WS_ZR), DFF, (const float*)(A.ws + WS_S) + (size_t)(layer * 2 + 1) * T, (const float*)(A.ws + WS_SWUP) + (size_t)layer * NB * 5632};
            pg8::gemm_phase<pg8::EpiSwiGLU, pg8::StaticOrder, true, true>(lds, g, S, E);
        }
        GRID_BAR();
        {
            ARGS(); float* const X = A.out; const float* gate = (const float*)(A.ws + WS_MOD) + (size_t)layer * NB * 6144 + 5120;
            pg8::Gemm g{(const bf16*)(A.ws + WS_ZR), (const bf16*)(A.ws + WS_W2) + (size_t)layer * D * DFF, T, D, DFF}; pg8::StaticOrder S; S.init(T, D, G, (int)blockIdx.x);
            if (layer == 0) { pg8::EpiRes<true> E{X, X + (size_t)TP * D, X, gate, (float*)(A.ws + WS_S) + (size_t)2 * T, (const float*)(A.ws + WS_GP) + (size_t)2 * NB * D, (bf16*)(A.ws + WS_HA)};
                pg8::gemm_phase<pg8::EpiRes<true>, pg8::StaticOrder, true, true>(lds, g, S, E); }
            else { pg8::EpiRes<false> E{X, X + (size_t)TP * D, X, gate, nullptr, nullptr, nullptr};
                pg8::gemm_phase<pg8::EpiRes<false>, pg8::StaticOrder, true, true>(lds, g, S, E); }
        }
        GRID_BAR();
    }
    { ARGS(); TIDS(); float* const X = A.out; const int gw = blockIdx.x * NWAVES + wave, NGW = G * NWAVES;
      for (int mrow = gw; mrow < T; mrow += NGW) {
        f32x4* xr = (f32x4*)(X + (size_t)mrow * D) + lane; f32x4 v[4]; float s = 0.f;
#pragma unroll
        for (int j = 0; j < 4; ++j) { v[j] = xr[64 * j]; s += (v[j].x * v[j].x + v[j].y * v[j].y) + (v[j].z * v[j].z + v[j].w * v[j].w); }
        const float rstd = 1.f / sqrtf(wave_sum(s) * (1.f / D) + EPS);
#pragma unroll
        for (int j = 0; j < 4; ++j) xr[64 * j] = (v[j] * rstd) * ((const f32x4*)A.final_g)[lane + 64 * j];
      } }
}

extern "C" void kernel_launch(void* const* d_in, const int* in_sizes, int n_in, void* d_out, int out_size, void* d_ws, size_t ws_size, hipStream_t stream) {
    static int grid = 0;
    if (grid == 0) {
        if (n_in != 21 || out_size != T * D || ws_size < WS_END) { fprintf(stderr, "kernel_launch: unexpected shapes (n_in %d out %d ws %zu)\n", n_in, out_size, ws_size); grid = -1; return; }
        int dev = 0, cus = 0, per_cu = 0;
        hipGetDevice(&dev); hipDeviceGetAttribute(&cus, hipDeviceAttributeMultiprocessorCount, dev);
        hipFuncSetAttribute((const void*)hybrid_fwd, hipFuncAttributeMaxDynamicSharedMemorySize, LDS_BYTES);
        if (hipOccupancyMaxActiveBlocksPerMultiprocessor(&per_cu, (const void*)hybrid_fwd, NWAVES * 64, LDS_BYTES) != hipSuccess || per_cu < 1) per_cu = 1;
        (void)hipGetLastError();
        grid = cus * per_cu;
        if (grid != GRID) { fprintf(stderr, "kernel_launch: built for a %d-workgroup resident grid, device offers %d\n", GRID, grid); grid = -1; return; }
    }
    if (grid < 0) return;
    Args a{};
    const float** p = (const float**)&a;
    for (int i = 0; i < 21; ++i) p[i] = (const float*)d_in[i];
    a.out = (float*)d_out; a.ws = (unsigned char*)d_ws;
    void* args[] = {&a};
    hipError_t e = hipLaunchCooperativeKernel((const void*)hybrid_fwd, dim3(grid), dim3(NWAVES * 64), args, LDS_BYTES, stream);
    if (e != hipSuccess) fprintf(stderr, "cooperative launch failed: %s (grid %d)\n", hipGetErrorString(e), grid);
}
```

Measured before the change: 2.891 ms.

## Stage attention and pooling operands through LDS with coalesced global loads and stores

Flash-attention K, Q and output fragments now move through a per-wave LDS image using row-coalesced 16-byte global accesses, replacing strided per-lane fragment loads. V loading is deferred into the compute step. The pooling branch stages its neighbourhood window in LDS once instead of re-reading global memory for each tap, and writes its output through LDS. Pool weights are pre-swizzled into MFMA fragment order, the relative-position bias table is padded to simplify masking, and SwiGLU is rewritten in paired form. The cost is more LDS per wave, which may lower occupancy, and extra LDS round trips and waits.

```diff
diff --git a/kernel.hip b/kernel.hip
--- a/kernel.hip
+++ b/kernel.hip
@@ -80,7 +80,9 @@
 #undef EPI_TBL
     }
 };
-__device__ __forceinline__ float silu_f(float x) { return x * __builtin_amdgcn_rcpf(1.0f + __builtin_amdgcn_exp2f(-1.4426950408889634f * x)); }
+typedef float f32x2v __attribute__((ext_vector_type(2)));
+__device__ __forceinline__ f32x2v swiglu2(f32x2v g, f32x2v u) { const f32x2v t = g * (-1.4426950408889634f); f32x2v e; e.x = __builtin_amdgcn_exp2f(t.x); e.y = __builtin_amdgcn_exp2f(t.y);
+    const f32x2v d = e + 1.0f; f32x2v r; r.x = __builtin_amdgcn_rcpf(d.x); r.y = __builtin_amdgcn_rcpf(d.y); return (g * u) * r; }
 struct EpiSwiGLU {
     static constexpr bool PERM = true, AFTER_DRAIN = false;
     bf16_t* O; int ldc; const float* ssq; const float* sw;
@@ -96,8 +98,9 @@
         for (int rg = 0; rg < 8; ++rg) { const int ai = rg >> 2, m = rg & 3; const int row = row0 + ai * HALF + m * 16; bf16_t* rowp = O + (size_t)row * ldc + col0;
                 const float rstd = __builtin_amdgcn_rsqf(sq[rg] * (1.0f / 1024.0f) + 1e-6f);
                 const f32x4 g0 = acc[ai][0][m][0] * rstd + sg0, g1 = acc[ai][0][m][1] * rstd + sg1, u0 = acc[ai][1][m][0] * rstd + su0, u1 = acc[ai][1][m][1] * rstd + su1;
-                u32x4 w; w.x = cvt_pk_bf16(silu_f(g0[0]) * u0[0], silu_f(g0[1]) * u0[1]); w.y = cvt_pk_bf16(silu_f(g0[2]) * u0[2], silu_f(g0[3]) * u0[3]);
-                w.z = cvt_pk_bf16(silu_f(g1[0]) * u1[0], silu_f(g1[1]) * u1[1]); w.w = cvt_pk_bf16(silu_f(g1[2]) * u1[2], silu_f(g1[3]) * u1[3]);
+                const f32x2v r0 = swiglu2((f32x2v){g0[0], g0[1]}, (f32x2v){u0[0], u0[1]}), r1 = swiglu2((f32x2v){g0[2], g0[3]}, (f32x2v){u0[2], u0[3]});
+                const f32x2v r2 = swiglu2((f32x2v){g1[0], g1[1]}, (f32x2v){u1[0], u1[1]}), r3 = swiglu2((f32x2v){g1[2], g1[3]}, (f32x2v){u1[2], u1[3]});
+                u32x4 w; w.x = cvt_pk_bf16(r0.x, r0.y); w.y = cvt_pk_bf16(r1.x, r1.y); w.z = cvt_pk_bf16(r2.x, r2.y); w.w = cvt_pk_bf16(r3.x, r3.y);
                 *(u32x4*)rowp = w; }
     }
 };
@@ -315,6 +318,8 @@
                 *odd_w_in, *sink, *conv_w, *conv_b, *odd_w_out;
     float* out; unsigned char* ws;
 };
+typedef const __attribute__((address_space(4))) Args* CArgsPtr;
+__device__ __forceinline__ CArgsPtr args_ptr() { CArgsPtr p = (CArgsPtr)__builtin_amdgcn_kernarg_segment_ptr(); asm volatile("" : "+s"(p)); return p; }
 
 template <class RowMap>
 __device__ __forceinline__ void p0_transpose_item(const float* W, int K, int N, bf16* WT, LAS float* scr, int item, int lane, RowMap rowmap) {
@@ -388,53 +393,23 @@
 }
 
 #define MFMA32(a, b, c) __builtin_amdgcn_mfma_f32_32x32x16_bf16((a), (b), (c), 0, 0, 0)
-struct KVFrag { bf16x8 kf[4]; v4u vld[4]; };
-__device__ __forceinline__ void flash_load(KVFrag& f, const bf16* Kp, const bf16* Vp, int ldz, int lane) {
-    const int r32 = lane & 31, hi = lane >> 5;
-#pragma unroll
-    for (int ds = 0; ds < 4; ++ds) f.kf[ds] = *(const bf16x8*)(Kp + (size_t)r32 * ldz + 16 * ds + 8 * hi);
-#pragma unroll
-    for (int i = 0; i < 4; ++i) f.vld[i] = *(const v4u*)(Vp + (size_t)((lane >> 3) + 8 * i) * ldz + (lane & 7) * 8);
+struct KVFrag { v4u kld[4]; };
+constexpr int KROW = 144, FL_K = 0, FL_V = 4608, FL_BYTES = 8704;
+__device__ __forceinline__ void flash_load(KVFrag& f, const bf16* Kp, int ldz, int lane) {
+#pragma unroll
+    for (int i = 0; i < 4; ++i) f.kld[i] = *(const v4u*)(Kp + (size_t)((lane >> 3) + 8 * i) * ldz + (lane & 7) * 8);
     asm volatile("" ::: "memory");
 }
-template <class SF>
-__device__ __forceinline__ void flash_compute(const KVFrag& f, LAS unsigned char* vt, const bf16x8 (&qf)[4], float& m, float& l, f32x16 (&o)[2], int lane, const SF& sf) {
-    const int hi = lane >> 5;
-    f32x16 p = {};
-#pragma unroll
-    for (int ds = 0; ds < 4; ++ds) p = MFMA32(f.kf[ds], qf[ds], p);
-#pragma unroll
-    for (int i = 0; i < 4; ++i) *(LAS v4u*)(vt + ((lane >> 3) + 8 * i) * 128 + (lane & 7) * 16) = f.vld[i];
-    float mx = -INFINITY;
-#pragma unroll
-    for (int r = 0; r < 16; ++r) { p[r] = sf(p[r], r); mx = fmaxf(mx, p[r]); }
-    mx = fmaxf(mx, __shfl_xor(mx, 32));
-    const float mnew = fmaxf(m, mx);
-    if (__builtin_amdgcn_ballot_w64(mnew > m) != 0ull) {
-        const float alpha = __builtin_amdgcn_exp2f(m - mnew); l *= alpha;
-#pragma unroll
-        for (int r = 0; r < 16; ++r) { o[0][r] *= alpha; o[1][r] *= alpha; }
-        m = mnew;
-    }
-    float rs = 0.f;
-#pragma unroll
-    for (int r = 0; r < 16; ++r) { p[r] = __builtin_amdgcn_exp2f(p[r] - m); rs += p[r]; }
-    l += rs;
-    bf16x8 pb[2];
-#pragma unroll
-    for (int s = 0; s < 2; ++s) { v4u w; w.x = pg8::cvt_pk_bf16(p[8 * s], p[8 * s + 1]); w.y = pg8::cvt_pk_bf16(p[8 * s + 2], p[8 * s + 3]); w.z = pg8::cvt_pk_bf16(p[8 * s + 4], p[8 * s + 5]); w.w = pg8::cvt_pk_bf16(p[8 * s + 6], p[8 * s + 7]); pb[s] = __builtin_bit_cast(bf16x8, w); }
+template <class RP>
+__device__ __forceinline__ void frag_rows_via_lds(bf16x8 (&fr)[4], LAS unsigned char* img, int lane, const RP& rowptr) {
+    v4u t[4];
+#pragma unroll
+    for (int i = 0; i < 4; ++i) t[i] = *(const v4u*)(rowptr((lane >> 3) + 8 * i) + (lane & 7) * 8);
+#pragma unroll
+    for (int i = 0; i < 4; ++i) *(LAS v4u*)(img + ((lane >> 3) + 8 * i) * KROW + (lane & 7) * 16) = t[i];
     LDS_WAIT();
-    const int i16 = lane & 15, q4 = i16 >> 2, p4 = i16 & 3, blk = (lane >> 4) & 1;
-#pragma unroll
-    for (int dh = 0; dh < 2; ++dh)
-#pragma unroll
-        for (int s = 0; s < 2; ++s) {
-            const LAS unsigned char* a0 = vt + (16 * s + 4 * hi + q4) * 128 + (32 * dh + 16 * blk) * 2 + 8 * p4;
-            const s16x4 lo = __builtin_bit_cast(s16x4, __builtin_amdgcn_ds_read_tr16_b64_v4i16((LAS s16x4*)a0));
-            const s16x4 hh = __builtin_bit_cast(s16x4, __builtin_amdgcn_ds_read_tr16_b64_v4i16((LAS s16x4*)(a0 + 8 * 128)));
-            const bf16x8 vf = __builtin_shufflevector(lo, hh, 0, 1, 2, 3, 4, 5, 6, 7);
-            o[dh] = MFMA32(vf, pb[s], o[dh]);
-        }
+#pragma unroll
+    for (int ds = 0; ds < 4; ++ds) fr[ds] = *(const LAS bf16x8*)(img + (lane & 31) * KROW + 32 * ds + 16 * (lane >> 5));
     LDS_WAIT();
 }
 struct FState { float m, l; f32x16 o[2]; };
@@ -461,25 +436,33 @@
     pb1 = __builtin_bit_cast(bf16x8, w1); return __builtin_bit_cast(bf16x8, w0);
 }
 template <class SFA, class SFB>
-__device__ __forceinline__ void flash_compute2(KVFrag& f, bool has_next, const bf16* nK, const bf16* nV, int ldz, LAS unsigned char* vt, const bf16x8 (&qa)[4], const bf16x8 (&qb)[4],
+__device__ __forceinline__ void flash_compute2(KVFrag& f, const bf16* cV, bool has_next, const bf16* nK, int ldz, LAS unsigned char* vt, const bf16x8 (&qa)[4], const bf16x8 (&qb)[4],
                                                FState& sa, FState& sb, int lane, const SFA& sfa, const SFB& sfb) {
     const int hi = lane >> 5;
+    v4u vld[4];
+#pragma unroll
+    for (int i = 0; i < 4; ++i) { *(LAS v4u*)(vt + FL_K + ((lane >> 3) + 8 * i) * KROW + (lane & 7) * 16) = f.kld[i]; vld[i] = *(const v4u*)(cV + (size_t)((lane >> 3) + 8 * i) * ldz + (lane & 7) * 8); }
+    asm volatile("" ::: "memory");
+    LDS_WAIT();
     f32x16 pa = {}, pbv = {};
-#pragma unroll
-    for (int ds = 0; ds < 4; ++ds) { pa = MFMA32(f.kf[ds], qa[ds], pa); pbv = MFMA32(f.kf[ds], qb[ds], pbv); }
-#pragma unroll
-    for (int i = 0; i < 4; ++i) *(LAS v4u*)(vt + ((lane >> 3) + 8 * i) * 128 + (lane & 7) * 16) = f.vld[i];
-    if (has_next) flash_load(f, nK, nV, ldz, lane);
+    { bf16x8 kf[4];
+#pragma unroll
+      for (int ds = 0; ds < 4; ++ds) kf[ds] = *(const LAS bf16x8*)(vt + FL_K + (lane & 31) * KROW + 32 * ds + 16 * hi);
+#pragma unroll
+      for (int ds = 0; ds < 4; ++ds) { pa = MFMA32(kf[ds], qa[ds], pa); pbv = MFMA32(kf[ds], qb[ds], pbv); } }
+    if (has_next) flash_load(f, nK, ldz, lane);
     bf16x8 a0, a1, b0, b1;
     a0 = flash_softmax(pa, sa, sfa, a1);
     b0 = flash_softmax(pbv, sb, sfb, b1);
+#pragma unroll
+    for (int i = 0; i < 4; ++i) *(LAS v4u*)(vt + FL_V + ((lane >> 3) + 8 * i) * 128 + (lane & 7) * 16) = vld[i];
     LDS_WAIT();
     const int i16 = lane & 15, q4 = i16 >> 2, p4 = i16 & 3, blk = (lane >> 4) & 1;
 #pragma unroll
     for (int dh = 0; dh < 2; ++dh)
 #pragma unroll
         for (int s = 0; s < 2; ++s) {
-            const LAS unsigned char* a_ = vt + (16 * s + 4 * hi + q4) * 128 + (32 * dh + 16 * blk) * 2 + 8 * p4;
+            const LAS unsigned char* a_ = vt + FL_V + (16 * s + 4 * hi + q4) * 128 + (32 * dh + 16 * blk) * 2 + 8 * p4;
             const s16x4 lo = __builtin_bit_cast(s16x4, __builtin_amdgcn_ds_read_tr16_b64_v4i16((LAS s16x4*)a_));
             const s16x4 hh = __builtin_bit_cast(s16x4, __builtin_amdgcn_ds_read_tr16_b64_v4i16((LAS s16x4*)(a_ + 8 * 128)));
             const bf16x8 vf = __builtin_shufflevector(lo, hh, 0, 1, 2, 3, 4, 5, 6, 7);
@@ -488,13 +471,21 @@
         }
     LDS_WAIT();
 }
-__device__ __forceinline__ void flash_store(bf16* orow, const f32x16 (&o)[2], float l, int lane) {
-    const int hi = lane >> 5; const float inv = 1.0f / (l + __shfl_xor(l, 32));
+template <class RP>
+__device__ __forceinline__ void flash_store(LAS unsigned char* img, const RP& orow, const f32x16 (&o)[2], float l, int lane) {
+    const int hi = lane >> 5, r32 = lane & 31; const float inv = 1.0f / (l + __shfl_xor(l, 32));
 #pragma unroll
     for (int dh = 0; dh < 2; ++dh)
 #pragma unroll
-        for (int g = 0; g < 4; ++g) { v2u w; w.x = pk2(o[dh][4 * g] * inv, o[dh][4 * g + 1] * inv); w.y = pk2(o[dh][4 * g + 2] * inv, o[dh][4 * g + 3] * inv);
-            *(v2u*)(orow + 32 * dh + 8 * g + 4 * hi) = w; }
+        for (int g = 0; g < 4; ++g) { v2u w; w.x = pg8::cvt_pk_bf16(o[dh][4 * g] * inv, o[dh][4 * g + 1] * inv); w.y = pg8::cvt_pk_bf16(o[dh][4 * g + 2] * inv, o[dh][4 * g + 3] * inv);
+            *(LAS v2u*)(img + r32 * KROW + (32 * dh + 8 * g + 4 * hi) * 2) = w; }
+    LDS_WAIT();
+    v4u t[4];
+#pragma unroll
+    for (int i = 0; i < 4; ++i) t[i] = *(const LAS v4u*)(img + ((lane >> 3) + 8 * i) * KROW + (lane & 7) * 16);
+#pragma unroll
+    for (int i = 0; i < 4; ++i) *(v4u*)(orow((lane >> 3) + 8 * i) + (lane & 7) * 8) = t[i];
+    LDS_WAIT();
 }
 
 __device__ __forceinline__ void p0_phase(const Args& A, LAS unsigned char* lds, int tid, int lane, int wave, int G) {
@@ -544,21 +535,26 @@
             if (r < 2 * I_W1) { const int l = r / I_W1; p0_transpose_item(A.w1 + (size_t)l * D * DFF, D, DFF, (bf16*)(A.ws + WS_W13) + (size_t)l * 5632 * D, scr, r % I_W1, lane, MapW1()); continue; } r -= 2 * I_W1;
             if (r < 2 * I_W1) { const int l = r / I_W1; p0_transpose_item(A.w3 + (size_t)l * D * DFF, D, DFF, (bf16*)(A.ws + WS_W13) + (size_t)l * 5632 * D, scr, r % I_W1, lane, MapW3()); continue; } r -= 2 * I_W1;
             if (r < 2 * I_W2) { const int l = r / I_W2; p0_transpose_item(A.w2 + (size_t)l * DFF * D, DFF, D, (bf16*)(A.ws + WS_W2) + (size_t)l * D * DFF, scr, r % I_W2, lane, MapId()); continue; } r -= 2 * I_W2;
-            { const int g = r / I_PW; p0_transpose_item(A.pool_w + (size_t)g * 128 * 128, 128, 128, (bf16*)(A.ws + WS_PW) + (size_t)g * 128 * 128, scr, r % I_PW, lane, MapId()); }
+            {
+              const int g = r / I_PW, rem = r % I_PW, et = rem >> 1, kh = rem & 1; const float* pw = A.pool_w + (size_t)g * 128 * 128; bf16* dst = (bf16*)(A.ws + WS_PW);
+#pragma unroll
+              for (int kk = 0; kk < 4; ++kk) { const int ks = kh * 4 + kk; const int e = 32 * et + (lane & 31), c0_ = 16 * ks + 8 * (lane >> 5);
+                  v4u o; o.x = pk2(pw[(size_t)(c0_ + 0) * 128 + e], pw[(size_t)(c0_ + 1) * 128 + e]); o.y = pk2(pw[(size_t)(c0_ + 2) * 128 + e], pw[(size_t)(c0_ + 3) * 128 + e]);
+                  o.z = pk2(pw[(size_t)(c0_ + 4) * 128 + e], pw[(size_t)(c0_ + 5) * 128 + e]); o.w = pk2(pw[(size_t)(c0_ + 6) * 128 + e], pw[(size_t)(c0_ + 7) * 128 + e]);
+                  *(v4u*)(dst + ((size_t)((g * 4 + et) * 8 + ks) * 64 + lane) * 8) = o; } }
         }
         (void)ws16;
     }
 }
 
-struct SfNA { const LAS float* rp; bool rowok; int cq, cs, kc0, hi;
-    __device__ __forceinline__ float operator()(float p, int r) const { const int kc = kc0 + crow(r, hi); const bool ok = rowok && (kc >= cs) && (kc < cs + 16); int dc = kc - cq + 15; dc = dc < 0 ? 0 : (dc > 30 ? 30 : dc);
-        return ok ? p * (0.125f * LOG2E) + rp[dc] : -INFINITY; } };
+struct SfNA { const LAS float* rp; int wb, hi;
+    __device__ __forceinline__ float operator()(float p, int r) const { const int cr = crow(r, hi); const bool ok = (unsigned)(wb + cr) < 16u; return ok ? p * (0.125f * LOG2E) + rp[cr] : -INFINITY; } };
 __device__ __forceinline__ void even_mixer_phase(const Args& A, LAS unsigned char* lds, int tid, int lane, int wave, int G) {
     const bf16* Z = (const bf16*)(A.ws + WS_ZR); bf16* AO = (bf16*)(A.ws + WS_HA);
     LAS float* rpb = (LAS float*)lds;
-    for (int i = tid; i < 8 * 15 * 31; i += NWAVES * 64) rpb[i] = A.rpb[i] * LOG2E;
+    for (int i = tid; i < 8 * 15 * 64; i += NWAVES * 64) { const int dc = (i & 63) - 16; rpb[i] = (dc >= 0 && dc < 31) ? A.rpb[(i >> 6) * 31 + dc] * LOG2E : 0.f; }
     __syncthreads();
-    LAS unsigned char* vt = lds + 16384 + wave * 4096;
+    LAS unsigned char* vt = lds + 32768 + wave * 13056;
     const int gw = blockIdx.x * NWAVES + wave, NGW = G * NWAVES; const int r32 = lane & 31, hi = lane >> 5;
     constexpr int NTT = T / 32;
     constexpr int NQT = T / 64;
@@ -574,66 +570,84 @@
         int kc0 = c0 - 8; kc0 = kc0 < 0 ? 0 : (kc0 > 32 ? 32 : kc0);
         const size_t qta = (size_t)sb + rqa * 64 + cq, qtb = qta + 128;
         bf16x8 qa[4], qb[4];
-#pragma unroll
-        for (int ds = 0; ds < 4; ++ds) { qa[ds] = *(const bf16x8*)(Z + qta * EVEN_IN + hh * 64 + 16 * ds + 8 * hi); qb[ds] = *(const bf16x8*)(Z + qtb * EVEN_IN + hh * 64 + 16 * ds + 8 * hi); }
+        const size_t tokbase = (size_t)sb + r0 * 64 + c0;
+        frag_rows_via_lds(qa, vt + FL_K, lane, [&](int rr) { return Z + (tokbase + (rr >> 4) * 64 + (rr & 15)) * EVEN_IN + hh * 64; });
+        frag_rows_via_lds(qb, vt + FL_K, lane, [&](int rr) { return Z + (tokbase + 128 + (rr >> 4) * 64 + (rr & 15)) * EVEN_IN + hh * 64; });
         FState sa, sbs; sa.m = -1e30f; sa.l = 0.f; sa.o[0] = f32x16{}; sa.o[1] = f32x16{}; sbs.m = -1e30f; sbs.l = 0.f; sbs.o[0] = f32x16{}; sbs.o[1] = f32x16{};
         const bf16* kbase = Z + ((size_t)sb + rs0 * 64 + kc0) * EVEN_IN + 512 + hh * 64;
         KVFrag f;
-        flash_load(f, kbase, kbase + 512, EVEN_IN, lane);
+        flash_load(f, kbase, EVEN_IN, lane);
 #pragma unroll 1
         for (int i = 0; i < nkr; ++i) {
             const int kr = rs0 + i; const bf16* nk = kbase + (size_t)(i + 1) * 64 * EVEN_IN;
             int dra = kr - rqa + 7; dra = dra < 0 ? 0 : (dra > 14 ? 14 : dra); int drb = kr - rqb + 7; drb = drb < 0 ? 0 : (drb > 14 ? 14 : drb);
-            SfNA sfa{rpb + (hh * 15 + dra) * 31, kr >= rsa && kr < rsa + 8, cq, cs, kc0, hi}, sfb{rpb + (hh * 15 + drb) * 31, kr >= rsb && kr < rsb + 8, cq, cs, kc0, hi};
-            flash_compute2(f, i + 1 < nkr, nk, nk + 512, EVEN_IN, vt, qa, qb, sa, sbs, lane, sfa, sfb);
-        }
-        flash_store(AO + qta * D + hh * 64, sa.o, sa.l, lane);
-        flash_store(AO + qtb * D + hh * 64, sbs.o, sbs.l, lane);
-    }
+            const int dcb = kc0 - cq + 15, wbase = dcb - (cs - cq + 15);
+            SfNA sfa{rpb + (hh * 15 + dra) * 64 + 16 + dcb, (kr >= rsa && kr < rsa + 8) ? wbase : 0x40000000, hi}, sfb{rpb + (hh * 15 + drb) * 64 + 16 + dcb, (kr >= rsb && kr < rsb + 8) ? wbase : 0x40000000, hi};
+            flash_compute2(f, nk - (size_t)64 * EVEN_IN + 512, i + 1 < nkr, nk, EVEN_IN, vt, qa, qb, sa, sbs, lane, sfa, sfb);
+        }
+        flash_store(vt + FL_K, [&](int rr) { return AO + (tokbase + (rr >> 4) * 64 + (rr & 15)) * D + hh * 64; }, sa.o, sa.l, lane);
+        flash_store(vt + FL_K, [&](int rr) { return AO + (tokbase + 128 + (rr >> 4) * 64 + (rr & 15)) * D + hh * 64; }, sbs.o, sbs.l, lane);
+    }
+    { int lane_p = lane; asm volatile("" : "+v"(lane_p));
+    const int lane = lane_p, r32 = lane & 31, hi = lane >> 5;
+    const float* const pool_scale = args_ptr()->pool_scale;
     const bf16* PW = (const bf16*)(A.ws + WS_PW);
 #pragma unroll 1
     for (int it = gw; it < NTT * 4; it += NGW) {
         const int g = it / NTT, tt = it % NTT, t0 = tt * 32, w = 2 << g, half = w >> 1;
         const int L = t0 < TP ? LP : LS, pos0 = t0 & (L - 1), sb = t0 - pos0, pos = pos0 + r32;
         const int lo = pos - half < 0 ? 0 : pos - half, hiw = pos + half > L ? L : pos + half; const float rc = 1.0f / (float)(hiw - lo);
-        const bf16* ub = Z + 1536 + g * 128 + 8 * hi;
+#pragma unroll
+        for (int i = 0; i < 12; ++i) { const int row = (lane >> 4) + 4 * i; int tp = pos0 - 8 + row; tp = tp < 0 ? 0 : (tp >= L ? L - 1 : tp);
+            const v4u v = *(const v4u*)(Z + (size_t)(sb + tp) * EVEN_IN + 1536 + g * 128 + (lane & 15) * 8);
+            *(LAS v4u*)(vt + row * 272 + (lane & 15) * 16) = v; }
+        LDS_WAIT();
+        const LAS unsigned char* lrow = vt + (r32 + 8 - half) * 272 + hi * 16;
         float sm[8][8];
 #pragma unroll
         for (int ks = 0; ks < 8; ++ks)
 #pragma unroll
             for (int e = 0; e < 8; ++e) sm[ks][e] = 0.f;
 #pragma unroll 2
-        for (int j = 0; j < w; ++j) { int tp = pos - half + j; const float wt = (tp >= 0 && tp < L) ? 1.0f : 0.0f; tp = tp < 0 ? 0 : (tp >= L ? L - 1 : tp);
-            const bf16* up = ub + (size_t)(sb + tp) * EVEN_IN;
+        for (int j = 0; j < w; ++j) { const int tp = pos - half + j; const float wt = (tp >= 0 && tp < L) ? 1.0f : 0.0f;
             v4u v[8];
 #pragma unroll
-            for (int ks = 0; ks < 8; ++ks) v[ks] = *(const v4u*)(up + 16 * ks);
+            for (int ks = 0; ks < 8; ++ks) v[ks] = *(const LAS v4u*)(lrow + j * 272 + 32 * ks);
 #pragma unroll
             for (int ks = 0; ks < 8; ++ks) { sm[ks][0] += wt * bflo(v[ks].x); sm[ks][1] += wt * bfhi(v[ks].x); sm[ks][2] += wt * bflo(v[ks].y); sm[ks][3] += wt * bfhi(v[ks].y);
                 sm[ks][4] += wt * bflo(v[ks].z); sm[ks][5] += wt * bfhi(v[ks].z); sm[ks][6] += wt * bflo(v[ks].w); sm[ks][7] += wt * bfhi(v[ks].w); } }
         bf16x8 bfr[8];
-        { const bf16* up = ub + (size_t)(sb + pos) * EVEN_IN;
-#pragma unroll
-          for (int ks = 0; ks < 8; ++ks) { const v4u u = *(const v4u*)(up + 16 * ks);
+        { const LAS unsigned char* crow_ = vt + (r32 + 8) * 272 + hi * 16;
+#pragma unroll
+          for (int ks = 0; ks < 8; ++ks) { const v4u u = *(const LAS v4u*)(crow_ + 32 * ks);
             v4u mx; mx.x = pg8::cvt_pk_bf16(sm[ks][0] * rc - bflo(u.x), sm[ks][1] * rc - bfhi(u.x)); mx.y = pg8::cvt_pk_bf16(sm[ks][2] * rc - bflo(u.y), sm[ks][3] * rc - bfhi(u.y));
             mx.z = pg8::cvt_pk_bf16(sm[ks][4] * rc - bflo(u.z), sm[ks][5] * rc - bfhi(u.z)); mx.w = pg8::cvt_pk_bf16(sm[ks][6] * rc - bflo(u.w), sm[ks][7] * rc - bfhi(u.w));
             bfr[ks] = __builtin_bit_cast(bf16x8, mx); } }
+        LDS_WAIT();
 #pragma unroll
         for (int et = 0; et < 4; ++et) { f32x16 acc = {};
 #pragma unroll
-            for (int ks = 0; ks < 8; ++ks) { const bf16x8 af = *(const bf16x8*)(PW + (size_t)g * 16384 + (size_t)(32 * et + r32) * 128 + 16 * ks + 8 * hi); acc = MFMA32(af, bfr[ks], acc); }
-            bf16* orow = AO + (size_t)(t0 + r32) * D + 512 + g * 128 + 32 * et; const float* scl = A.pool_scale + g * 128 + 32 * et;
+            for (int ks = 0; ks < 8; ++ks) { const bf16x8 af = *(const bf16x8*)(PW + ((size_t)((g * 4 + et) * 8 + ks) * 64 + lane) * 8); acc = MFMA32(af, bfr[ks], acc); }
+            const float* scl = pool_scale + g * 128 + 32 * et;
 #pragma unroll
             for (int q = 0; q < 4; ++q) { const f32x4 sv = *(const f32x4*)(scl + 8 * q + 4 * hi); v2u wv; wv.x = pg8::cvt_pk_bf16(acc[4 * q] * sv.x, acc[4 * q + 1] * sv.y); wv.y = pg8::cvt_pk_bf16(acc[4 * q + 2] * sv.z, acc[4 * q + 3] * sv.w);
-                *(v2u*)(orow + 8 * q + 4 * hi) = wv; } }
-    }
+                *(LAS v2u*)(vt + r32 * 272 + (32 * et + 8 * q + 4 * hi) * 2) = wv; } }
+        LDS_WAIT();
+        { v4u t[8];
+#pragma unroll
+          for (int i = 0; i < 8; ++i) t[i] = *(const LAS v4u*)(vt + ((lane >> 4) + 4 * i) * 272 + (lane & 15) * 16);
+#pragma unroll
+          for (int i = 0; i < 8; ++i) *(v4u*)(AO + (size_t)(t0 + (lane >> 4) + 4 * i) * D + 512 + g * 128 + (lane & 15) * 8) = t[i]; }
+        LDS_WAIT();
+    }
+}
 }
 
 struct SfSWA { int mode, qi, hi;
     __device__ __forceinline__ float operator()(float p, int r) const { const int ki = crow(r, hi); const bool ok = mode == 0 || (mode < 0 ? ki >= qi : ki <= qi); return ok ? p * (0.125f * LOG2E) : -INFINITY; } };
 __device__ __forceinline__ void odd_mixer_phase(const Args& A, LAS unsigned char* lds, int tid, int lane, int wave, int G) {
     const bf16* Z = (const bf16*)(A.ws + WS_ZR); bf16* AO = (bf16*)(A.ws + WS_HA);
-    LAS unsigned char* vt = lds + 16384 + wave * 4096;
+    LAS unsigned char* vt = lds + 16384 + wave * FL_BYTES;
     const int gw = blockIdx.x * NWAVES + wave, NGW = G * NWAVES; const int r32 = lane & 31, hi = lane >> 5;
     constexpr int NTT = T / 32;
 #pragma unroll 1
@@ -641,22 +655,22 @@
         const int hp = it / NTT, tt = it % NTT, t0 = tt * 32, hq = hp * 2, kvh = hp >> 1;
         const int L = t0 < TP ? LP : LS, pos0 = t0 & (L - 1), sb = t0 - pos0;
         bf16x8 qa[4], qb[4];
-#pragma unroll
-        for (int ds = 0; ds < 4; ++ds) { qa[ds] = *(const bf16x8*)(Z + (size_t)(t0 + r32) * ODD_IN + hq * 64 + 16 * ds + 8 * hi); qb[ds] = *(const bf16x8*)(Z + (size_t)(t0 + r32) * ODD_IN + hq * 64 + 64 + 16 * ds + 8 * hi); }
+        frag_rows_via_lds(qa, vt + FL_K, lane, [&](int rr) { return Z + (size_t)(t0 + rr) * ODD_IN + hq * 64; });
+        frag_rows_via_lds(qb, vt + FL_K, lane, [&](int rr) { return Z + (size_t)(t0 + rr) * ODD_IN + hq * 64 + 64; });
         FState sa, sbs; sa.m = A.sink[hq] * LOG2E; sa.l = hi == 0 ? 1.0f : 0.0f; sa.o[0] = f32x16{}; sa.o[1] = f32x16{};
         sbs.m = A.sink[hq + 1] * LOG2E; sbs.l = hi == 0 ? 1.0f : 0.0f; sbs.o[0] = f32x16{}; sbs.o[1] = f32x16{};
         int jlo = -(pos0 >> 5); jlo = jlo < -4 ? -4 : jlo; int jhi = (L - 32 - pos0) >> 5; jhi = jhi > 4 ? 4 : jhi;
         const bf16* kbase = Z + ((size_t)sb + pos0) * ODD_IN + 512 + kvh * 64;
         KVFrag f;
-        flash_load(f, kbase + (ptrdiff_t)jlo * 32 * ODD_IN, kbase + (ptrdiff_t)jlo * 32 * ODD_IN + 128, ODD_IN, lane);
+        flash_load(f, kbase + (ptrdiff_t)jlo * 32 * ODD_IN, ODD_IN, lane);
 #pragma unroll 1
         for (int jt = jlo; jt <= jhi; ++jt) {
             const bf16* nk = kbase + (ptrdiff_t)(jt + 1) * 32 * ODD_IN;
             SfSWA sf{jt == -4 ? -1 : (jt == 4 ? 1 : 0), r32, hi};
-            flash_compute2(f, jt < jhi, nk, nk + 128, ODD_IN, vt, qa, qb, sa, sbs, lane, sf, sf);
-        }
-        flash_store(AO + (size_t)(t0 + r32) * D + hq * 64, sa.o, sa.l, lane);
-        flash_store(AO + (size_t)(t0 + r32) * D + hq * 64 + 64, sbs.o, sbs.l, lane);
+            flash_compute2(f, nk - (ptrdiff_t)32 * ODD_IN + 128, jt < jhi, nk, ODD_IN, vt, qa, qb, sa, sbs, lane, sf, sf);
+        }
+        flash_store(vt + FL_K, [&](int rr) { return AO + (size_t)(t0 + rr) * D + hq * 64; }, sa.o, sa.l, lane);
+        flash_store(vt + FL_K, [&](int rr) { return AO + (size_t)(t0 + rr) * D + hq * 64 + 64; }, sbs.o, sbs.l, lane);
     }
     {
         const int c = (tid & 63) * 8;
@@ -753,8 +767,6 @@
     __syncthreads();
 }
 
-typedef const __attribute__((address_space(4))) Args* CArgsPtr;
-__device__ __forceinline__ CArgsPtr args_ptr() { CArgsPtr p = (CArgsPtr)__builtin_amdgcn_kernarg_segment_ptr(); asm volatile("" : "+s"(p)); return p; }
 #if defined(__HIP_DEVICE_COMPILE__)
 #define ARGS() Args A; __builtin_memcpy(&A, (const __attribute__((address_space(4))) void*)args_ptr(), sizeof(Args))
 #else
```

Result: faster. 2.831 ms (-2.1%).
